# Kernel tuning notes

Hardware: AMD Instinct MI355X
Metric: run time of the kernel (lower is better)

Reference implementation:

```python
"""One inference step of a hybrid streaming encoder trunk (DEPTH layers, parallel head groups).

Each layer: RMSNorm -> ONE combined input projection whose columns are split among three
token-mixer head groups (Conformer convolution group, multi-scale causal pooling group,
RWKV-7 time-mixing group) -> group outputs concatenated -> ONE output projection -> residual;
then RMSNorm -> SwiGLU FFN -> residual. One final RMSNorm.

Inputs:
  x_prompt    (BATCH, SEQ, D_MODEL)        first SEQ frames of BATCH new streams (positions 0..SEQ-1)
  x_sample    (DEC_BATCH, DEC_SEQ, D_MODEL) next frames of DEC_BATCH running streams (positions PAST_LEN..)
  cache_conv  (DEPTH, DEC_BATCH, CONV_WIDTH-1, CONV_DIM)  last 30 depthwise-conv input rows (GLU outputs)
  cache_pool  (DEPTH, DEC_BATCH, POOL_MAX-1, POOL_DIM)    last 15 pooling-group input rows
  state_shift (DEPTH, DEC_BATCH, 1, RWKV_PROJ)           last projected RWKV row (token shift)
  state_wkv   (DEPTH, DEC_BATCH, RWKV_HEADS, HEAD_SIZE, HEAD_SIZE)  WKV-7 matrix state [value, key]
  followed by the weights (leading DEPTH axis, except norm_final).

Returns the tuple
  (y_prompt    (BATCH, SEQ, D_MODEL),
   y_sample    (DEC_BATCH, DEC_SEQ, D_MODEL),
   new_conv_prompt  (DEPTH, BATCH, CONV_WIDTH-1, CONV_DIM),
   new_pool_prompt  (DEPTH, BATCH, POOL_MAX-1, POOL_DIM),
   new_shift_prompt (DEPTH, BATCH, 1, RWKV_PROJ),
   new_wkv_prompt   (DEPTH, BATCH, RWKV_HEADS, HEAD_SIZE, HEAD_SIZE),
   new_conv_sample  (DEPTH, DEC_BATCH, CONV_WIDTH-1, CONV_DIM),
   new_pool_sample  (DEPTH, DEC_BATCH, POOL_MAX-1, POOL_DIM),
   new_shift_sample (DEPTH, DEC_BATCH, 1, RWKV_PROJ),
   new_wkv_sample   (DEPTH, DEC_BATCH, RWKV_HEADS, HEAD_SIZE, HEAD_SIZE))
"""
import jax, jax.numpy as jnp
from jax import lax

D_MODEL = 2048
BATCH = 4
SEQ = 2048
DEPTH = 4
DEC_BATCH = 16
DEC_SEQ = 64
PAST_LEN = 4096


CONV_DIM = D_MODEL // 4
CONV_WIDTH = 31
POOL_DIM = D_MODEL // 4
POOL_WINDOWS = (2, 4, 8, 16)
POOL_GROUPS = len(POOL_WINDOWS)
POOL_GROUP_DIM = POOL_DIM // POOL_GROUPS
POOL_MAX = max(POOL_WINDOWS)
RWKV_DIM = D_MODEL // 2
HEAD_SIZE = 64
RWKV_HEADS = RWKV_DIM // HEAD_SIZE
DECAY_LORA = 64
AAA_LORA = 64
GATE_LORA = 64
RWKV_PROJ = 3 * RWKV_DIM + DECAY_LORA + AAA_LORA + GATE_LORA
MIX_DIM = CONV_DIM + POOL_DIM + RWKV_DIM
IN_PROJ = 2 * CONV_DIM + POOL_DIM + RWKV_PROJ
D_FF = -(-(8 * D_MODEL) // (3 * 256)) * 256

RMS_EPS = 1e-6
LN_EPS = 1e-5
GN_EPS = 64e-5


def rms_norm(x, g):
    xf = x.astype(jnp.float32)
    y = xf * lax.rsqrt(jnp.mean(xf * xf, axis=-1, keepdims=True) + RMS_EPS)
    return (y * g.astype(jnp.float32)).astype(x.dtype)


def conv_mixer(z, hist, conv_w, conv_b, ln_g, ln_b):
    val, gate = jnp.split(z, 2, axis=-1)
    u = val * jax.nn.sigmoid(gate)
    u_pad = jnp.concatenate([hist.astype(u.dtype), u], axis=1)
    h = lax.conv_general_dilated(u_pad, conv_w[:, None, :].astype(u.dtype), window_strides=(1,),
                                 padding='VALID', dimension_numbers=('NWC', 'WIO', 'NWC'),
                                 feature_group_count=CONV_DIM) + conv_b
    hf = h.astype(jnp.float32)
    mu = jnp.mean(hf, axis=-1, keepdims=True)
    var = jnp.mean(jnp.square(hf - mu), axis=-1, keepdims=True)
    hn = (hf - mu) * lax.rsqrt(var + LN_EPS) * ln_g.astype(jnp.float32) + ln_b.astype(jnp.float32)
    out = jax.nn.silu(hn).astype(z.dtype)
    return out, u_pad[:, -(CONV_WIDTH - 1):]


def pool_mixer(p, hist, start_pos, pool_w, pool_scale):
    B, L, _ = p.shape
    p_pad = jnp.concatenate([hist.astype(p.dtype), p], axis=1)
    pf = p_pad.astype(jnp.float32)
    csum = jnp.concatenate([jnp.zeros_like(pf[:, :1]), jnp.cumsum(pf, axis=1)], axis=1)
    end = csum[:, POOL_MAX:]
    pos = start_pos + jnp.arange(L)
    means = []
    for gi, w in enumerate(POOL_WINDOWS):
        sl = slice(gi * POOL_GROUP_DIM, (gi + 1) * POOL_GROUP_DIM)
        begin = csum[:, POOL_MAX - w:POOL_MAX - w + L, sl]
        cnt = jnp.minimum(w, pos + 1).astype(jnp.float32)[None, :, None]
        means.append((end[..., sl] - begin) / cnt)
    d = (jnp.concatenate(means, axis=-1) - pf[:, POOL_MAX - 1:]).astype(p.dtype)
    d = jnp.einsum('blgc,gcd->blgd', d.reshape(B, L, POOL_GROUPS, POOL_GROUP_DIM), pool_w)
    out = d.reshape(B, L, POOL_DIM) * pool_scale
    return out, p_pad[:, -(POOL_MAX - 1):]


def rwkv_mixer(q, shift_prev, wkv_state, mu, w0, w_up, a0, a_up, g_up, k_k, k_a, r_k, gn_g, gn_b):
    B, L, _ = q.shape
    H, N = RWKV_HEADS, HEAD_SIZE
    f32 = jnp.float32
    q_prev = jnp.concatenate([shift_prev.astype(q.dtype), q[:, :-1]], axis=1)
    qs = q + (q_prev - q) * mu
    c0 = 3 * RWKV_DIM
    r, k, v, w_lo, a_lo, g_lo = jnp.split(
        qs, [RWKV_DIM, 2 * RWKV_DIM, c0, c0 + DECAY_LORA, c0 + DECAY_LORA + AAA_LORA], axis=-1)
    w = -jax.nn.softplus(-(w0 + jnp.tanh(w_lo) @ w_up).astype(f32)) - 0.5
    decay = jnp.exp(-jnp.exp(w))
    a = jax.nn.sigmoid((a0 + a_lo @ a_up).astype(f32))
    g = jax.nn.sigmoid(g_lo) @ g_up
    hd = lambda t: t.astype(f32).reshape(B, L, H, N)
    r, k, v, decay, a = hd(r), hd(k), hd(v), hd(decay), hd(a)
    kk = k * k_k.astype(f32).reshape(H, N)
    kk = kk * lax.rsqrt(jnp.maximum(jnp.sum(kk * kk, axis=-1, keepdims=True), 1e-24))
    k = k * (1.0 + (a - 1.0) * k_a.astype(f32).reshape(H, N))

    def step(S, inp):
        r_t, w_t, k_t, v_t, kk_t, a_t = inp
        sa = jnp.einsum('bhij,bhj->bhi', S, -kk_t)
        S = (S * w_t[:, :, None, :] + sa[..., None] * (kk_t * a_t)[:, :, None, :]
             + v_t[..., None] * k_t[:, :, None, :])
        return S, jnp.einsum('bhij,bhj->bhi', S, r_t)

    xs = tuple(jnp.moveaxis(t, 1, 0) for t in (r, decay, k, v, kk, a))
    S_final, y = lax.scan(step, wkv_state.astype(f32), xs)
    y = jnp.moveaxis(y, 0, 1)
    ym = jnp.mean(y, axis=-1, keepdims=True)
    yv = jnp.mean(jnp.square(y - ym), axis=-1, keepdims=True)
    yn = (y - ym) * lax.rsqrt(yv + GN_EPS) * gn_g.astype(f32).reshape(H, N) + gn_b.astype(f32).reshape(H, N)
    bonus = jnp.sum(r * k * r_k.astype(f32), axis=-1, keepdims=True) * v
    out = (yn + bonus).reshape(B, L, RWKV_DIM).astype(q.dtype) * g
    return out, q[:, -1:], S_final


def trunk(x, cache_conv, cache_pool, state_shift, state_wkv, start_pos,
          norm_mix, w_in, conv_w, conv_b, conv_ln_g, conv_ln_b, pool_w, pool_scale,
          shift_mu, decay_w0, decay_up, iclr_a0, iclr_up, gate_up, k_k, k_a, r_k, gn_g, gn_b,
          w_out, norm_ffn, ffn_gate, ffn_up, ffn_down, norm_final):
    conv_list, pool_list, shift_list, wkv_list = [], [], [], []
    for l in range(DEPTH):
        h = rms_norm(x, norm_mix[l])
        z = h @ w_in[l]
        z_conv, z_pool, z_rwkv = jnp.split(z, [2 * CONV_DIM, 2 * CONV_DIM + POOL_DIM], axis=-1)
        o_conv, c_new = conv_mixer(z_conv, cache_conv[l], conv_w[l], conv_b[l], conv_ln_g[l], conv_ln_b[l])
        o_pool, p_new = pool_mixer(z_pool, cache_pool[l], start_pos, pool_w[l], pool_scale[l])
        o_rwkv, s_new, S_new = rwkv_mixer(z_rwkv, state_shift[l], state_wkv[l], shift_mu[l], decay_w0[l],
                                          decay_up[l], iclr_a0[l], iclr_up[l], gate_up[l], k_k[l], k_a[l],
                                          r_k[l], gn_g[l], gn_b[l])
        x = x + jnp.concatenate([o_conv, o_pool, o_rwkv], axis=-1) @ w_out[l]
        h = rms_norm(x, norm_ffn[l])
        x = x + (jax.nn.silu(h @ ffn_gate[l]) * (h @ ffn_up[l])) @ ffn_down[l]
        conv_list.append(c_new)
        pool_list.append(p_new)
        shift_list.append(s_new)
        wkv_list.append(S_new)
    y = rms_norm(x, norm_final)
    return (y, jnp.stack(conv_list), jnp.stack(pool_list), jnp.stack(shift_list), jnp.stack(wkv_list))


def setup_inputs(seed: int = 0) -> dict:
    key = jax.random.key(seed)
    ks = iter(jax.random.split(key, 40))
    nrm = lambda shape, s: jax.random.normal(next(ks), shape, jnp.float32) * s
    uni = lambda shape, lo, hi: jax.random.uniform(next(ks), shape, jnp.float32, lo, hi)
    H, N = RWKV_HEADS, HEAD_SIZE
    return {
        'x_prompt': nrm((BATCH, SEQ, D_MODEL), 1.0),
        'x_sample': nrm((DEC_BATCH, DEC_SEQ, D_MODEL), 1.0),
        'cache_conv': nrm((DEPTH, DEC_BATCH, CONV_WIDTH - 1, CONV_DIM), 0.5),
        'cache_pool': nrm((DEPTH, DEC_BATCH, POOL_MAX - 1, POOL_DIM), 1.0),
        'state_shift': nrm((DEPTH, DEC_BATCH, 1, RWKV_PROJ), 1.0),
        'state_wkv': nrm((DEPTH, DEC_BATCH, H, N, N), 0.5),
        'norm_mix': 1.0 + nrm((DEPTH, D_MODEL), 0.05),
        'w_in': nrm((DEPTH, D_MODEL, IN_PROJ), D_MODEL ** -0.5),
        'conv_w': nrm((DEPTH, CONV_WIDTH, CONV_DIM), CONV_WIDTH ** -0.5),
        'conv_b': nrm((DEPTH, CONV_DIM), 0.02),
        'conv_ln_g': 1.0 + nrm((DEPTH, CONV_DIM), 0.05),
        'conv_ln_b': nrm((DEPTH, CONV_DIM), 0.02),
        'pool_w': nrm((DEPTH, POOL_GROUPS, POOL_GROUP_DIM, POOL_GROUP_DIM), POOL_GROUP_DIM ** -0.5),
        'pool_scale': uni((DEPTH, POOL_DIM), 0.5, 1.5),
        'shift_mu': uni((DEPTH, RWKV_PROJ), 0.0, 1.0),
        'decay_w0': uni((DEPTH, RWKV_DIM), -5.0, 1.0),
        'decay_up': nrm((DEPTH, DECAY_LORA, RWKV_DIM), 0.1),
        'iclr_a0': nrm((DEPTH, RWKV_DIM), 0.1),
        'iclr_up': nrm((DEPTH, AAA_LORA, RWKV_DIM), AAA_LORA ** -0.5),
        'gate_up': nrm((DEPTH, GATE_LORA, RWKV_DIM), GATE_LORA ** -0.5),
        'k_k': 0.85 + nrm((DEPTH, RWKV_DIM), 0.05),
        'k_a': 1.0 + nrm((DEPTH, RWKV_DIM), 0.05),
        'r_k': nrm((DEPTH, H, N), 0.1),
        'gn_g': 1.0 + nrm((DEPTH, RWKV_DIM), 0.05),
        'gn_b': nrm((DEPTH, RWKV_DIM), 0.02),
        'w_out': nrm((DEPTH, MIX_DIM, D_MODEL), MIX_DIM ** -0.5),
        'norm_ffn': 1.0 + nrm((DEPTH, D_MODEL), 0.05),
        'ffn_gate': nrm((DEPTH, D_MODEL, D_FF), D_MODEL ** -0.5),
        'ffn_up': nrm((DEPTH, D_MODEL, D_FF), D_MODEL ** -0.5),
        'ffn_down': nrm((DEPTH, D_FF, D_MODEL), D_FF ** -0.5),
        'norm_final': 1.0 + nrm((D_MODEL,), 0.05),
    }


def reference(x_prompt, x_sample, cache_conv, cache_pool, state_shift, state_wkv,
              norm_mix, w_in, conv_w, conv_b, conv_ln_g, conv_ln_b, pool_w, pool_scale,
              shift_mu, decay_w0, decay_up, iclr_a0, iclr_up, gate_up, k_k, k_a, r_k, gn_g, gn_b,
              w_out, norm_ffn, ffn_gate, ffn_up, ffn_down, norm_final):
    weights = (norm_mix, w_in, conv_w, conv_b, conv_ln_g, conv_ln_b, pool_w, pool_scale,
               shift_mu, decay_w0, decay_up, iclr_a0, iclr_up, gate_up, k_k, k_a, r_k, gn_g, gn_b,
               w_out, norm_ffn, ffn_gate, ffn_up, ffn_down, norm_final)
    bp = x_prompt.shape[0]
    dt = x_prompt.dtype
    zc = jnp.zeros((DEPTH, bp, CONV_WIDTH - 1, CONV_DIM), dt)
    zp = jnp.zeros((DEPTH, bp, POOL_MAX - 1, POOL_DIM), dt)
    zs = jnp.zeros((DEPTH, bp, 1, RWKV_PROJ), dt)
    zw = jnp.zeros((DEPTH, bp, RWKV_HEADS, HEAD_SIZE, HEAD_SIZE), jnp.float32)
    y_prompt, p_conv, p_pool, p_shift, p_wkv = trunk(x_prompt, zc, zp, zs, zw, 0, *weights)
    y_sample, s_conv, s_pool, s_shift, s_wkv = trunk(x_sample, cache_conv, cache_pool, state_shift,
                                                     state_wkv, PAST_LEN, *weights)
    return (y_prompt, y_sample, p_conv, p_pool, p_shift, p_wkv, s_conv, s_pool, s_shift, s_wkv)
```

## Files before the change

### kernel.hip

```cpp
#include <hip/hip_runtime.h>
#include <hip/hip_cooperative_groups.h>
#include <cstdio>
#include <cstdint>
namespace cg = cooperative_groups;

namespace pg8 {
#define PG8_LAS __attribute__((address_space(3)))
typedef unsigned short bf16_t;
typedef short bf16x8 __attribute__((ext_vector_type(8)));
typedef float f32x4 __attribute__((ext_vector_type(4)));
typedef unsigned u32x4 __attribute__((ext_vector_type(4)));
constexpr int BM = 256, BK = 64, HALF = 128, HTB = HALF * BK * 2  , STAGE_BYTES = 8 * HTB, NXCD = 8, WGM = 8;

__host__ __device__ __forceinline__ int lds_byte(int r, int c) { const int st = (r >> 4) * 2 + (c >> 5), rr = r & 15, cc = c & 31, ob = rr * 64 + cc * 2; return st * 1024 + (ob ^ (((ob >> 9) & 1) << 5)); }
__host__ __device__ __forceinline__ void stage_rc(int b, int& R, int& C) { const int st = b / 1024, sb = b % 1024, swz = sb ^ (((sb >> 9) & 1) << 5); R = (st >> 1) * 16 + swz / 64; C = (st & 1) * 32 + (swz % 64) / 2; }
__host__ __device__ __forceinline__ int perm32(int rho) { const int n = rho >> 4, i = rho & 15; return 8 * (i >> 2) + 4 * n + (i & 3); }

struct Unit { int pm, pn, k0, nt, part; };
struct Gemm { const bf16_t* A; const bf16_t* Bt; int M, N, K; };

struct StaticOrder {
    int nM, nN, nwg, G, c, ntfull;
    __host__ __device__ void init(int M, int N, int K, int G_, int c_) { nM = M / BM; nN = N / BM; nwg = nM * nN; G = G_; c = c_; ntfull = K / BK; }
    __host__ __device__ __forceinline__ bool next(int i, Unit& u) const {
        const long L = (long)i * G + c; if (L >= nwg) return false;
        int wgid = (int)L; { const int q = nwg / NXCD, r = nwg % NXCD, xcd = wgid % NXCD, off = wgid / NXCD; wgid = (xcd < r ? xcd * (q + 1) : r * (q + 1) + (xcd - r) * q) + off; }
        const int nig = WGM * nN, gid = wgid / nig, fm = gid * WGM, gsz = (nM - fm) < WGM ? (nM - fm) : WGM;
        u.pm = fm + ((wgid % nig) % gsz); u.pn = (wgid % nig) / gsz; u.k0 = 0; u.nt = ntfull; u.part = -1; return true;
    }
    __device__ __forceinline__ void a_ready(const Unit&) const {}
    __device__ __forceinline__ void done(const Unit&) const {}
};


struct TailOrder {
    int nN, G, c, ntfull;
    __host__ __device__ void init(int N, int K, int G_, int c_) { nN = N / BM; G = G_; c = c_; ntfull = K / BK; }
    __host__ __device__ __forceinline__ bool next(int i, Unit& u) const {
        const int L = i * G + c, nfull = 32 * nN;
        if (L >= nfull + 4 * nN * 8) return false;
        const bool full = L < nfull;
        int wgid = full ? L : 0; { const int q = nfull / NXCD, r = nfull % NXCD, xcd = wgid % NXCD, off = wgid / NXCD; wgid = (xcd < r ? xcd * (q + 1) : r * (q + 1) + (xcd - r) * q) + off; }
        const int nig = WGM * nN, gid = wgid / nig, fm = gid * WGM;
        const int fpm = fm + ((wgid % nig) % WGM), fpn = (wgid % nig) / WGM;
        const int ut = full ? 0 : L - nfull, tile = ut >> 3, ks = ut & 7, base = (ntfull / 8) & ~1, extra = (ntfull - 8 * base) / 2;
        const int tpm = 32 + tile / nN, tpn = tile % nN, tnt = base + (ks < extra ? 2 : 0), tk0 = ks * base + 2 * (ks < extra ? ks : extra);
        Unit r_; r_.pm = full ? fpm : tpm; r_.pn = full ? fpn : tpn; r_.k0 = full ? 0 : tk0; r_.nt = full ? ntfull : tnt; r_.part = full ? -1 : ks;
        u = r_; return true;
    }
    __device__ __forceinline__ void a_ready(const Unit&) const {}
    __device__ __forceinline__ void done(const Unit&) const {}
};

__device__ __forceinline__ unsigned cvt_pk_bf16(float lo, float hi) { unsigned r; asm volatile("v_cvt_pk_bf16_f32 %0, %1, %2" : "=v"(r) : "v"(lo), "v"(hi)); return r; }

struct EpiStoreF32 {
    static constexpr bool PERM = true, AFTER_DRAIN = false;
    float* O; int ldc;
    __device__ __forceinline__ void operator()(const f32x4 (&acc)[2][2][4][2], const Unit& u, int wr, int wc, int fr, int fq) const {
        const int row0 = u.pm * BM + wr * 64 + fr, col0 = u.pn * BM + wc * 32 + 8 * fq;
#pragma unroll
        for (int ai = 0; ai < 2; ++ai)
#pragma unroll
            for (int m = 0; m < 4; ++m) { float* rowp = O + (size_t)(row0 + ai * HALF + m * 16) * ldc + col0;
#pragma unroll
                for (int bj = 0; bj < 2; ++bj) { *(f32x4*)(rowp + bj * HALF) = acc[ai][bj][m][0]; *(f32x4*)(rowp + bj * HALF + 4) = acc[ai][bj][m][1]; } }
    }
};
struct EpiResAdd {
    static constexpr bool PERM = true, AFTER_DRAIN = false;
    float* O; int ldc; float* P;
    __device__ __forceinline__ void operator()(const f32x4 (&acc)[2][2][4][2], const Unit& u, int wr, int wc, int fr, int fq) const {
        const int row0 = u.pm * BM + wr * 64 + fr, col0 = u.pn * BM + wc * 32 + 8 * fq;
        if (u.part < 0) {
#pragma unroll
            for (int ai = 0; ai < 2; ++ai)
#pragma unroll
                for (int m = 0; m < 4; ++m) { float* rowp = O + (size_t)(row0 + ai * HALF + m * 16) * ldc + col0;
#pragma unroll
                    for (int bj = 0; bj < 2; ++bj) {
                        f32x4 a = *(const f32x4*)(rowp + bj * HALF), b = *(const f32x4*)(rowp + bj * HALF + 4);
                        *(f32x4*)(rowp + bj * HALF) = a + acc[ai][bj][m][0]; *(f32x4*)(rowp + bj * HALF + 4) = b + acc[ai][bj][m][1]; } }
        } else {
            float* base = P + (size_t)u.part * 1024 * ldc;
#pragma unroll
            for (int ai = 0; ai < 2; ++ai)
#pragma unroll
                for (int m = 0; m < 4; ++m) { float* rowp = base + (size_t)(row0 - 8192 + ai * HALF + m * 16) * ldc + col0;
#pragma unroll
                    for (int bj = 0; bj < 2; ++bj) { *(f32x4*)(rowp + bj * HALF) = acc[ai][bj][m][0]; *(f32x4*)(rowp + bj * HALF + 4) = acc[ai][bj][m][1]; } }
        }
    }
};
struct EpiSwiGLU {
    static constexpr bool PERM = true, AFTER_DRAIN = false;
    bf16_t* O; int ldc;
    __device__ __forceinline__ void operator()(const f32x4 (&acc)[2][2][4][2], const Unit& u, int wr, int wc, int fr, int fq) const {
        const int row0 = u.pm * BM + wr * 64 + fr, col0 = u.pn * HALF + wc * 32 + 8 * fq;
#pragma unroll
        for (int ai = 0; ai < 2; ++ai)
#pragma unroll
            for (int m = 0; m < 4; ++m) { bf16_t* rowp = O + (size_t)(row0 + ai * HALF + m * 16) * ldc + col0;
                float o[8];
#pragma unroll
                for (int n = 0; n < 2; ++n)
#pragma unroll
                    for (int j = 0; j < 4; ++j) { const float g = acc[ai][0][m][n][j], up = acc[ai][1][m][n][j]; o[n * 4 + j] = g * up * __builtin_amdgcn_rcpf(1.0f + __expf(-g)); }
                u32x4 w; w.x = cvt_pk_bf16(o[0], o[1]); w.y = cvt_pk_bf16(o[2], o[3]); w.z = cvt_pk_bf16(o[4], o[5]); w.w = cvt_pk_bf16(o[6], o[7]);
                *(u32x4*)rowp = w; }
    }
};

template <class Epi, class Sched, bool ALIGN_EPI = false, bool SP2 = false>
__device__ __forceinline__ void gemm_phase(PG8_LAS unsigned char* lds, const Gemm g, const Sched& S, const Epi& E, const int tid) {
    const int wid = __builtin_amdgcn_readfirstlane(tid >> 6), lane = tid & 63, wr = wid >> 2, wc = wid & 3, fr = lane & 15, fq = lane >> 4;
    const int K = g.K;
    unsigned voffA[2], voffB[2];
#pragma unroll
    for (int i = 0; i < 2; ++i) { int R, C; stage_rc(tid * 16 + i * 8192, R, C); const int Rb = Epi::PERM ? ((R & ~31) + perm32(R & 31)) : R;
        voffA[i] = (unsigned)(R * K + C) * 2u; voffB[i] = (unsigned)(Rb * K + C) * 2u; }
    const size_t kstep = (size_t)(BK * 2);
    const size_t hstep = (size_t)HALF * K * 2;
    const size_t tstep = 2 * hstep;
    const unsigned ldsw = (unsigned)wid * 1024u;
    const int aoff = lds_byte(wr * 64 + fr, fq * 8), boff = lds_byte(wc * 32 + fr, fq * 8);
#define PG8_SA(b, h) (((b) * 2 + (h)) * HTB)
#define PG8_SB(b, h) ((4 + (b) * 2 + (h)) * HTB)
#define PG8_STAGE(bufoff, gbase, voff) do { _Pragma("unroll") for (int _i = 0; _i < 2; ++_i) \
        __builtin_amdgcn_global_load_lds((const unsigned*)((const char*)(gbase) + (voff)[_i]), (PG8_LAS unsigned*)(lds + (bufoff) + ldsw + _i * 8192), 16, 0, 0); } while (0)
#define PG8_LDA(dst, b, h) do { _Pragma("unroll") for (int m = 0; m < 4; ++m) _Pragma("unroll") for (int k = 0; k < 2; ++k) dst[m][k] = *(const PG8_LAS bf16x8*)(lds + PG8_SA(b, h) + aoff + m * 2048 + k * 1024); } while (0)
#define PG8_LDB(dst, b, h) do { _Pragma("unroll") for (int n = 0; n < 2; ++n) _Pragma("unroll") for (int k = 0; k < 2; ++k) dst[n][k] = *(const PG8_LAS bf16x8*)(lds + PG8_SB(b, h) + boff + n * 2048 + k * 1024); } while (0)
#define PG8_MMA(ai, bj, At, Bt) do { __builtin_amdgcn_s_setprio(1); _Pragma("unroll") for (int m = 0; m < 4; ++m) _Pragma("unroll") for (int n = 0; n < 2; ++n) _Pragma("unroll") for (int k = 0; k < 2; ++k) \
        acc[ai][bj][m][n] = __builtin_amdgcn_mfma_f32_16x16x32_bf16(Bt[n][k], At[m][k], acc[ai][bj][m][n], 0, 0, 0); __builtin_amdgcn_s_setprio(0); } while (0)
#define PG8_WAIT_V(n) asm volatile("s_waitcnt vmcnt(" #n ")" ::: "memory")
#define PG8_WAIT_L(n) asm volatile("s_waitcnt lgkmcnt(" #n ")" ::: "memory")
#define PG8_BAR __builtin_amdgcn_s_barrier()
#define PG8_SCHED __builtin_amdgcn_sched_barrier(0)
    Unit cur, nxt; int ui = 0;
    if (!S.next(0, cur)) return;
    f32x4 acc[2][2][4][2];
#pragma unroll
    for (int a = 0; a < 2; ++a)
#pragma unroll
        for (int b = 0; b < 2; ++b)
#pragma unroll
            for (int m = 0; m < 4; ++m)
#pragma unroll
                for (int n = 0; n < 2; ++n) acc[a][b][m][n] = (f32x4){0.f, 0.f, 0.f, 0.f};
    bf16x8 At[4][2], B0[2][2], B1[2][2];
    const char* cA = (const char*)g.A + (size_t)cur.pm * tstep + (size_t)cur.k0 * kstep; const char* cB = (const char*)g.Bt + (size_t)cur.pn * tstep + (size_t)cur.k0 * kstep;
    S.a_ready(cur);
    if constexpr (SP2) {
        PG8_STAGE(PG8_SB(0, 0), cB, voffB); PG8_STAGE(PG8_SB(0, 1), cB + hstep, voffB); PG8_STAGE(PG8_SA(0, 0), cA, voffA); PG8_STAGE(PG8_SA(0, 1), cA + hstep, voffA);
        if (wr == 1) PG8_BAR;
        PG8_WAIT_V(2); PG8_BAR;
        PG8_STAGE(PG8_SB(1, 0), cB + kstep, voffB); PG8_STAGE(PG8_SA(1, 0), cA + kstep, voffA); PG8_STAGE(PG8_SB(1, 1), cB + hstep + kstep, voffB);
        PG8_WAIT_V(6); PG8_BAR;
    } else {
        PG8_STAGE(PG8_SB(0, 0), cB, voffB); PG8_STAGE(PG8_SA(0, 0), cA, voffA); PG8_STAGE(PG8_SB(0, 1), cB + hstep, voffB); PG8_STAGE(PG8_SA(0, 1), cA + hstep, voffA);
        if (wr == 1) PG8_BAR;
        PG8_WAIT_V(4); PG8_BAR;
        PG8_STAGE(PG8_SB(1, 0), cB + kstep, voffB); PG8_STAGE(PG8_SA(1, 0), cA + kstep, voffA); PG8_STAGE(PG8_SB(1, 1), cB + hstep + kstep, voffB);
        PG8_WAIT_V(6); PG8_BAR;
    }
    for (;;) {
        const bool has_next = S.next(ui + 1, nxt);
        const char* nA = has_next ? (const char*)g.A + (size_t)nxt.pm * tstep + (size_t)nxt.k0 * kstep : cA; const char* nB = has_next ? (const char*)g.Bt + (size_t)nxt.pn * tstep + (size_t)nxt.k0 * kstep : cB;
        const int nt = cur.nt;
        for (int t = 0; t < nt; t += 2) {
            const bool last = (t == nt - 2);
            const char* a1 = cA + (size_t)(t + 1) * kstep;
            const char* a2 = last ? nA : cA + (size_t)(t + 2) * kstep; const char* b2 = last ? nB : cB + (size_t)(t + 2) * kstep;
            const char* a3 = a2 + kstep; const char* b3 = b2 + kstep;
            if (last && has_next) S.a_ready(nxt);
            if constexpr (SP2) {
            PG8_LDB(B0, 0, 0); PG8_LDB(B1, 0, 1); PG8_SCHED; PG8_LDA(At, 0, 0); PG8_STAGE(PG8_SA(1, 1), a1 + hstep, voffA);
            PG8_WAIT_V(8); PG8_WAIT_L(0); PG8_BAR; PG8_MMA(0, 0, At, B0); PG8_MMA(0, 1, At, B1); PG8_BAR; PG8_SCHED;
            PG8_LDA(At, 0, 1); PG8_STAGE(PG8_SB(0, 0), b2, voffB); PG8_STAGE(PG8_SB(0, 1), b2 + hstep, voffB); PG8_STAGE(PG8_SA(0, 0), a2, voffA);
            PG8_WAIT_V(8); PG8_WAIT_L(0); PG8_BAR; PG8_MMA(1, 0, At, B0); PG8_MMA(1, 1, At, B1); PG8_BAR; PG8_SCHED;
            PG8_LDB(B0, 1, 0); PG8_LDB(B1, 1, 1); PG8_SCHED; PG8_LDA(At, 1, 0); PG8_STAGE(PG8_SA(0, 1), a2 + hstep, voffA);
            PG8_WAIT_V(8); PG8_WAIT_L(0); PG8_BAR; PG8_MMA(0, 0, At, B0); PG8_MMA(0, 1, At, B1); PG8_BAR; PG8_SCHED;
            PG8_LDA(At, 1, 1); PG8_STAGE(PG8_SB(1, 0), b3, voffB); PG8_STAGE(PG8_SB(1, 1), b3 + hstep, voffB); PG8_STAGE(PG8_SA(1, 0), a3, voffA);
            PG8_WAIT_V(8); PG8_WAIT_L(0); PG8_BAR; PG8_MMA(1, 0, At, B0); PG8_MMA(1, 1, At, B1); PG8_BAR; PG8_SCHED;
            } else {
            PG8_LDB(B0, 0, 0); PG8_SCHED; PG8_LDA(At, 0, 0); PG8_STAGE(PG8_SA(1, 1), a1 + hstep, voffA);
            PG8_WAIT_L(8); PG8_BAR; PG8_WAIT_L(0); PG8_MMA(0, 0, At, B0); PG8_BAR; PG8_SCHED;
            PG8_LDB(B1, 0, 1); PG8_STAGE(PG8_SB(0, 0), b2, voffB);
            PG8_BAR; PG8_WAIT_L(0); PG8_MMA(0, 1, At, B1); PG8_BAR;
            PG8_LDA(At, 0, 1); PG8_STAGE(PG8_SA(0, 0), a2, voffA);
            PG8_BAR; PG8_WAIT_L(0); PG8_MMA(1, 0, At, B0); PG8_BAR; PG8_SCHED;
            PG8_STAGE(PG8_SB(0, 1), b2 + hstep, voffB);
            PG8_WAIT_V(6); PG8_BAR; PG8_MMA(1, 1, At, B1); PG8_BAR;
            PG8_LDB(B0, 1, 0); PG8_SCHED; PG8_LDA(At, 1, 0); PG8_STAGE(PG8_SA(0, 1), a2 + hstep, voffA);
            PG8_WAIT_L(8); PG8_BAR; PG8_WAIT_L(0); PG8_MMA(0, 0, At, B0); PG8_BAR; PG8_SCHED;
            PG8_LDB(B1, 1, 1); PG8_STAGE(PG8_SB(1, 0), b3, voffB);
            PG8_BAR; PG8_WAIT_L(0); PG8_MMA(0, 1, At, B1); PG8_BAR;
            PG8_LDA(At, 1, 1); PG8_STAGE(PG8_SA(1, 0), a3, voffA);
            PG8_BAR; PG8_WAIT_L(0); PG8_MMA(1, 0, At, B0); PG8_BAR; PG8_SCHED;
            PG8_STAGE(PG8_SB(1, 1), b3 + hstep, voffB);
            PG8_WAIT_V(6); PG8_BAR; PG8_MMA(1, 1, At, B1); PG8_BAR;
            }
        }
        if constexpr (ALIGN_EPI) { if (wr == 0) PG8_BAR; }
        if constexpr (!Epi::AFTER_DRAIN) { E(acc, cur, wr, wc, fr, fq); S.done(cur); }
        if (!has_next) break;
#pragma unroll
        for (int a = 0; a < 2; ++a)
#pragma unroll
            for (int b = 0; b < 2; ++b)
#pragma unroll
                for (int m = 0; m < 4; ++m)
#pragma unroll
                    for (int n = 0; n < 2; ++n) acc[a][b][m][n] = (f32x4){0.f, 0.f, 0.f, 0.f};
        cur = nxt; cA = nA; cB = nB; ++ui;
        if constexpr (ALIGN_EPI) { if (wr == 1) PG8_BAR; }
    }
    PG8_WAIT_V(0);
    if constexpr (!ALIGN_EPI) { if (wr == 0) PG8_BAR; }
    PG8_BAR;
    if constexpr (Epi::AFTER_DRAIN) { E.fused(acc, cur, wr, wc, fr, fq, lds, wid, lane); S.done(cur); }
#undef PG8_SA
#undef PG8_SB
#undef PG8_STAGE
#undef PG8_LDA
#undef PG8_LDB
#undef PG8_MMA
#undef PG8_WAIT_V
#undef PG8_WAIT_L
#undef PG8_BAR
#undef PG8_SCHED
}
}

#define LAS __attribute__((address_space(3)))
typedef unsigned short bf16;
typedef float f32x4 __attribute__((ext_vector_type(4)));
typedef float f32x2 __attribute__((ext_vector_type(2)));
typedef unsigned u32x4 __attribute__((ext_vector_type(4)));
typedef unsigned u32x2 __attribute__((ext_vector_type(2)));
typedef short bfx8 __attribute__((ext_vector_type(8)));
#define XB_TMO      128
#define XB_XCNT(j)  (256  + 64 * (j))
#define XB_XSUB(j)  (1280 + 64 * (j))
#define XB_XGEN(j)  (2304 + 64 * (j))
#define XB_TOP      3328
#define XB_TOPGEN   3392
#define XCD_BAR_WORDS 3456
#define XB_SPIN_CAP (1u << 18)

__device__ __forceinline__ unsigned xb_ld(unsigned* p)              { return __hip_atomic_load(p, __ATOMIC_RELAXED, __HIP_MEMORY_SCOPE_AGENT); }
__device__ __forceinline__ unsigned xb_add(unsigned* p, unsigned v) { return __hip_atomic_fetch_add(p, v, __ATOMIC_RELAXED, __HIP_MEMORY_SCOPE_AGENT); }
__device__ __forceinline__ unsigned xb_xcc_id() { return (unsigned)__builtin_amdgcn_s_getreg((3 << 11) | 20) & 0xFu; }
#define XB_SPIN(cond, bar) do { unsigned _sp = 0; while (cond) { __builtin_amdgcn_s_sleep(1); \
    if ((++_sp & 255u) == 0u) { if (xb_ld(&(bar)[XB_TMO])) break; if (_sp > XB_SPIN_CAP) { atomicAdd(&(bar)[XB_TMO], 1u); break; } } } } while (0)

struct XcdBarrier {
    unsigned* bar; unsigned x;
    volatile LAS unsigned* st;
};

__device__ __forceinline__ XcdBarrier xcd_barrier_post(unsigned* bar, volatile LAS unsigned* st, int tid) {
    XcdBarrier b; b.bar = bar; b.x = xb_xcc_id(); b.st = st;
    if (tid == 0) (void)xb_add(&bar[XB_XCNT(b.x)], 1u);
    return b;
}
__device__ __forceinline__ void xcd_barrier_complete(unsigned* bar, unsigned x, unsigned& nloc, unsigned& nx) {
    const unsigned G = gridDim.x * gridDim.y * gridDim.z;
    unsigned sum, cnt, mine, sp = 0u;
    for (;;) {
        sum = 0u; cnt = 0u; mine = 0u;
#pragma unroll
        for (unsigned j = 0; j < 16; ++j) { const unsigned c = xb_ld(&bar[XB_XCNT(j)]); sum += c; cnt += (c > 0u) ? 1u : 0u; mine = (j == x) ? c : mine; }
        if (sum == G) break;
        __builtin_amdgcn_s_sleep(1);
        if ((++sp & 255u) == 0u) { if (xb_ld(&bar[XB_TMO])) break; if (sp > XB_SPIN_CAP) { atomicAdd(&bar[XB_TMO], 1u); break; } }
    }
    nloc = mine > 0u ? mine : 1u; nx = cnt > 0u ? cnt : 1u;
}

__device__ __forceinline__ void xcd_barrier(const XcdBarrier& b, int tid) {
    asm volatile("s_waitcnt vmcnt(0)" ::: "memory");
    __syncthreads();
    if (tid == 0) {
        unsigned* bar = b.bar;
        __builtin_amdgcn_s_waitcnt(0);
        unsigned nloc = b.st[0], nx = b.st[1];
        if (nloc == 0u) { xcd_barrier_complete(bar, b.x, nloc, nx); b.st[0] = nloc; b.st[1] = nx; }
        const unsigned old = xb_add(&bar[XB_XSUB(b.x)], 1u);
        const unsigned gen = old / nloc;
        if (old + 1u == (gen + 1u) * nloc) {
            __builtin_amdgcn_fence(__ATOMIC_RELEASE, "agent");
            asm volatile("s_waitcnt vmcnt(0)" ::: "memory");
            const unsigned og = xb_add(&bar[XB_TOP], 1u);
            const unsigned tg = og / nx;
            if (og + 1u == (tg + 1u) * nx) xb_add(&bar[XB_TOPGEN], 1u);
            else XB_SPIN(xb_ld(&bar[XB_TOPGEN]) == tg, bar);
            __builtin_amdgcn_fence(__ATOMIC_ACQUIRE, "agent");
            xb_add(&bar[XB_XGEN(b.x)], 1u);
            asm volatile("s_waitcnt vmcnt(0)" ::: "memory");
        } else {
            XB_SPIN(xb_ld(&bar[XB_XGEN(b.x)]) == gen, bar);
            __builtin_amdgcn_fence(__ATOMIC_ACQUIRE, "agent");
            asm volatile("s_waitcnt vmcnt(0)" ::: "memory");
        }
    }
    __syncthreads();
}

constexpr int NWAVES = 8, NTHR = 512;
constexpr int TP = 8192, TS = 1024, T = 9216, D = 2048, NIN = 4800, NZ = 4864, FF = 5632, NGU = 11264;
constexpr int NH = 16, HS = 64, RD = 1024, RP = 3264, DEPTH = 4;
constexpr int ZQ = 1536;
constexpr float RMS_EPS = 1e-6f, LN_EPS = 1e-5f, GN_EPS = 64e-5f;
constexpr int SCR = 384;
constexpr size_t O_Y = 0;
constexpr size_t O_CONV_P = (size_t)T * D;
constexpr size_t O_POOL_P = O_CONV_P + (size_t)DEPTH * 4 * 30 * 512;
constexpr size_t O_SHIFT_P = O_POOL_P + (size_t)DEPTH * 4 * 15 * 512;
constexpr size_t O_WKV_P = O_SHIFT_P + (size_t)DEPTH * 4 * RP;
constexpr size_t O_CONV_S = O_WKV_P + (size_t)DEPTH * 4 * NH * 4096;
constexpr size_t O_POOL_S = O_CONV_S + (size_t)DEPTH * 16 * 30 * 512;
constexpr size_t O_SHIFT_S = O_POOL_S + (size_t)DEPTH * 16 * 15 * 512;
constexpr size_t O_WKV_S = O_SHIFT_S + (size_t)DEPTH * 16 * RP;
constexpr size_t O_END = O_WKV_S + (size_t)DEPTH * 16 * NH * 4096;
constexpr size_t WS_POOLW = 131072;
constexpr size_t WS_UPS = 262144;
constexpr size_t WS_WIN = 1u << 20;
constexpr size_t WS_WOUT = WS_WIN + (size_t)NZ * D * 2;
constexpr size_t WS_WGU = WS_WOUT + (size_t)D * D * 2;
constexpr size_t WS_WDN = WS_WGU + (size_t)NGU * D * 2;
constexpr size_t WS_X = WS_WDN + (size_t)D * FF * 2;
constexpr size_t WS_XN = WS_X + (size_t)T * D * 4;
constexpr size_t WS_MIX = WS_XN + (size_t)T * D * 2;
constexpr size_t WS_Z = WS_MIX + (size_t)T * D * 2;
constexpr size_t WS_ACT = WS_Z;
constexpr size_t WS_SC = WS_Z + (size_t)T * NZ * 4;
constexpr size_t WS_PART = WS_SC;
constexpr size_t WS_Y = WS_SC + (size_t)T * NH * SCR * 4;
constexpr size_t WS_G = WS_Y + (size_t)T * RD * 4;
constexpr size_t WS_RK = WS_G + (size_t)T * RD * 4;
constexpr int NC = 16, CL = 128;
constexpr size_t WS_PQ = WS_RK + (size_t)T * NH * 4;
constexpr size_t WS_S0 = WS_PQ + (size_t)64 * NC * 2 * 4096 * 4;
constexpr size_t WS_GB = WS_S0 + (size_t)64 * NC * 4096 * 4;
constexpr size_t WS_END = WS_GB + (size_t)TP * RD * 4;
static_assert((size_t)T * FF * 2 <= (size_t)T * NZ * 4, "act overlay fits in z");
constexpr int LDS_BYTES = 147456;

#ifndef REP_PREP
#define REP_PREP 1
#endif
#ifndef REP_POOL
#define REP_POOL 1
#endif
#ifndef REP_CONV
#define REP_CONV 1
#endif
#ifndef REP_P1
#define REP_P1 1
#endif
#ifndef REP_CB
#define REP_CB 1
#endif
#ifndef REP_MIXA
#define REP_MIXA 1
#endif
#ifndef REP_SCAN
#define REP_SCAN 1
#endif
#ifndef REP_POST
#define REP_POST 1
#endif
#ifndef REP_CVT
#define REP_CVT 1
#endif
#ifdef NO_SYNC
#define GSYNC() __syncthreads()
#else
#define GSYNC() do { int w_ = wave0; asm volatile("" : "+s"(w_)); xcd_barrier(xbar, w_ * 64 + (int)__builtin_amdgcn_mbcnt_hi(~0u, __builtin_amdgcn_mbcnt_lo(~0u, (unsigned)launder_v(0)))); } while (0)
#endif
struct Params { const float* in[31]; float* out; unsigned char* ws; };
typedef const __attribute__((address_space(4))) Params* KP;
__device__ __forceinline__ KP kargs() { KP k = (KP)__builtin_amdgcn_kernarg_segment_ptr(); asm volatile("" : "+s"(k)); return k; }
__device__ __forceinline__ int launder_v(int v) { asm volatile("" : "+v"(v)); return v; }
#define PH_BEGIN() KP kp = kargs(); int wave_ = wave0; asm volatile("" : "+s"(wave_)); const int wave = wave_; const int lane = (int)__builtin_amdgcn_mbcnt_hi(~0u, __builtin_amdgcn_mbcnt_lo(~0u, (unsigned)launder_v(0))); const int tid = wave * 64 + lane; \
    const int nb = gridDim.x, bid = blockIdx.x, gw = bid * NWAVES + wave, ngw = nb * NWAVES; unsigned char* const ws = kp->ws; (void)lane; (void)wave; (void)gw; (void)ngw; (void)ws; (void)nb; (void)bid

__device__ __forceinline__ float wave_sum(float v) {
#pragma unroll
    for (int o = 1; o < 64; o <<= 1) v += __shfl_xor(v, o);
    return v;
}
__device__ __forceinline__ unsigned f2bf(float f) { unsigned u = __builtin_bit_cast(unsigned, f); return (u + 0x7fffu + ((u >> 16) & 1u)) >> 16; }
__device__ __forceinline__ unsigned pk2(float lo, float hi) { return f2bf(lo) | (f2bf(hi) << 16); }
__device__ __forceinline__ float sigm(float x) { return 1.0f / (1.0f + __expf(-x)); }

__device__ __forceinline__ void transpose_item(const float* W, int K, int N, bf16* WT, int mode, LAS float* scr, int item, int lane) {
    const int nblk = N / 32, kb = item / nblk, nb = item % nblk, k0 = 64 * kb, n0 = 32 * nb;
    const int drow0 = (mode == 0) ? n0 : ((n0 >> 7) * 256 + (n0 & 127) + (mode == 2 ? 128 : 0));
    float wv[32];
#pragma unroll
    for (int i = 0; i < 32; ++i) { const int kk = 2 * i + (lane >> 5); wv[i] = W[(size_t)(k0 + kk) * N + n0 + (lane & 31)]; }
#pragma unroll
    for (int i = 0; i < 32; ++i) { const int kk = 2 * i + (lane >> 5); scr[kk * 33 + (lane & 31)] = wv[i]; }
    asm volatile("s_waitcnt lgkmcnt(0)" ::: "memory");
    const int c = lane & 7;
#pragma unroll
    for (int j = 0; j < 4; ++j) { const int n = (lane >> 3) + 8 * j; const LAS float* s = scr + (8 * c) * 33 + n;
        u32x4 o; o.x = pk2(s[0 * 33], s[1 * 33]); o.y = pk2(s[2 * 33], s[3 * 33]); o.z = pk2(s[4 * 33], s[5 * 33]); o.w = pk2(s[6 * 33], s[7 * 33]);
        *(u32x4*)(WT + (size_t)(drow0 + n) * K + k0 + 8 * c) = o; }
    asm volatile("s_waitcnt lgkmcnt(0)" ::: "memory");
}
__device__ __forceinline__ void convert_weights(KP kp, int l, LAS unsigned char* lds, int gw, int ngw, int wave, int lane) {
    LAS float* scr = (LAS float*)(lds + wave * 16384);
    unsigned char* ws = kp->ws;
    bf16* WIN = (bf16*)(ws + WS_WIN); bf16* WOUT = (bf16*)(ws + WS_WOUT); bf16* WGU = (bf16*)(ws + WS_WGU); bf16* WDN = (bf16*)(ws + WS_WDN);
    constexpr int I_IN = (D / 64) * (NIN / 32), I_OUT = (D / 64) * (D / 32), I_G = (D / 64) * (FF / 32), I_D = (FF / 64) * (D / 32);
    constexpr int I_P = 4 * 8, I_U = 3 * 32;
    constexpr int NITEMS = I_IN + I_OUT + 2 * I_G + I_D + I_P + I_U;
    for (int it = gw; it < NITEMS; it += ngw) {
        int r = it;
        if (r < I_IN) { transpose_item(kp->in[7] + (size_t)l * D * NIN, D, NIN, WIN, 0, scr, r, lane); continue; } r -= I_IN;
        if (r < I_OUT) { transpose_item(kp->in[25] + (size_t)l * D * D, D, D, WOUT, 0, scr, r, lane); continue; } r -= I_OUT;
        if (r < I_G) { transpose_item(kp->in[27] + (size_t)l * D * FF, D, FF, WGU, 1, scr, r, lane); continue; } r -= I_G;
        if (r < I_G) { transpose_item(kp->in[28] + (size_t)l * D * FF, D, FF, WGU, 2, scr, r, lane); continue; } r -= I_G;
        if (r < I_D) { transpose_item(kp->in[29] + (size_t)l * FF * D, FF, D, WDN, 0, scr, r, lane); continue; } r -= I_D;
        if (r < I_P) { const int g = r >> 3; transpose_item(kp->in[12] + (size_t)((l * 4 + g) * 128) * 128, 128, 128, (bf16*)(ws + WS_POOLW) + (size_t)g * 128 * 128, 0, scr, r & 7, lane); continue; } r -= I_P;
        { const int m = r >> 5; const float* src = (m == 0 ? kp->in[16] : (m == 1 ? kp->in[18] : kp->in[19])) + (size_t)l * 64 * RD;
          transpose_item(src, 64, RD, (bf16*)(ws + WS_UPS) + (size_t)m * RD * 64, 0, scr, r & 31, lane); }
    }
    { const unsigned z = (unsigned)launder_v(0); for (int e = gw * 64 + lane; e < 16384; e += ngw * 64) ((u32x4*)(WIN + (size_t)NIN * D))[e] = (u32x4){z, z, z, z}; }
}
__device__ __forceinline__ void norm_rows(const float* sa, const float* sb, const float* g, float* xcopy, bf16* xn, float* fout, const float* part, int gw, int ngw, int lane) {
    for (int m = gw; m < T; m += ngw) {
        const float* row = (m < TP) ? sa + (size_t)m * D : sb + (size_t)(m - TP) * D;
        f32x4 v[8]; float ss = 0.f;
#pragma unroll
        for (int j = 0; j < 8; ++j) v[j] = ((const f32x4*)row)[lane + 64 * j];
        if (part && m >= TP) {
#pragma unroll
            for (int k = 0; k < 8; ++k)
#pragma unroll
                for (int j = 0; j < 8; ++j) v[j] += ((const f32x4*)(part + ((size_t)k * 1024 + (m - TP)) * D))[lane + 64 * j];
#pragma unroll
            for (int j = 0; j < 8; ++j) ((f32x4*)(const_cast<float*>(sb) + (size_t)(m - TP) * D))[lane + 64 * j] = v[j];
        }
#pragma unroll
        for (int j = 0; j < 8; ++j) ss += (v[j].x * v[j].x + v[j].y * v[j].y) + (v[j].z * v[j].z + v[j].w * v[j].w);
        const float rinv = 1.0f / sqrtf(wave_sum(ss) * (1.0f / D) + RMS_EPS);
#pragma unroll
        for (int j = 0; j < 8; ++j) {
            if (xcopy) ((f32x4*)(xcopy + (size_t)m * D))[lane + 64 * j] = v[j];
            const f32x4 gj = ((const f32x4*)g)[lane + 64 * j];
            const f32x4 y = v[j] * rinv * gj;
            if (xn) { u32x2 o; o.x = pk2(y.x, y.y); o.y = pk2(y.z, y.w); ((u32x2*)(xn + (size_t)m * D))[lane + 64 * j] = o; }
            if (fout) ((f32x4*)(fout + (size_t)m * D))[lane + 64 * j] = y;
        }
    }
}

__device__ __forceinline__ void conv_item(KP kp, int l, int item, LAS float* lds, int tid_in) {
    const int tid = launder_v(tid_in);
    const float* Z = (const float*)(kp->ws + WS_Z); bf16* MIX = (bf16*)(kp->ws + WS_MIX);
    const int t0 = item * 32;
    int s, tau0, Ls; bool prompt;
    if (t0 < TP) { s = t0 >> 11; tau0 = t0 & 2047; Ls = 2048; prompt = true; } else { s = (t0 - TP) >> 6; tau0 = (t0 - TP) & 63; Ls = 64; prompt = false; }
    const int c = tid;
    const float* cw = kp->in[8] + (size_t)l * 31 * 512;
    float w[31];
#pragma unroll
    for (int j = 0; j < 31; ++j) w[j] = cw[j * 512 + c];
    const float bias = kp->in[9][l * 512 + c];
    float acc[32];
#pragma unroll
    for (int i = 0; i < 32; ++i) acc[i] = bias;
    const bool first = (tau0 == 0), lastit = (tau0 + 32 == Ls);
    float* oc = prompt ? kp->out + O_CONV_P + (size_t)((l * 4 + s) * 30) * 512 : kp->out + O_CONV_S + (size_t)((l * 16 + s) * 30) * 512;
    const float* cc = kp->in[2] + (size_t)((l * 16 + s) * 30) * 512;
#pragma unroll
    for (int hf = 0; hf < 2; ++hf) {
        float pv[31], pg[31];
#pragma unroll
        for (int k = 0; k < 31; ++k) { const int ii = hf * 31 + k;
            if (ii < 30 && first) { pv[k] = prompt ? 0.f : cc[ii * 512 + c]; pg[k] = 0.f; }
            else { const float* zr = Z + (size_t)(t0 + ii - 30) * NZ; pv[k] = zr[c]; pg[k] = zr[512 + c]; } }
#pragma unroll
        for (int k = 0; k < 31; ++k) { const int ii = hf * 31 + k;
            const float u = (ii < 30 && first) ? pv[k] : pv[k] * sigm(pg[k]);
            if (ii >= 32 && lastit) oc[(ii - 32) * 512 + c] = u;
#pragma unroll
            for (int oi = 0; oi < 32; ++oi) { const int j = ii - oi; if (j >= 0 && j <= 30) acc[oi] += w[j] * u; }
        }
    }
#pragma unroll
    for (int oi = 0; oi < 32; ++oi) lds[oi * 512 + c] = acc[oi];
    __syncthreads();
    const int wave = tid >> 6, lane = tid & 63;
    const f32x4 g0 = *(const f32x4*)(kp->in[10] + l * 512 + lane * 8), g1 = *(const f32x4*)(kp->in[10] + l * 512 + lane * 8 + 4);
    const f32x4 b0 = *(const f32x4*)(kp->in[11] + l * 512 + lane * 8), b1 = *(const f32x4*)(kp->in[11] + l * 512 + lane * 8 + 4);
#pragma unroll
    for (int q = 0; q < 4; ++q) {
        const int oi = wave * 4 + q;
        f32x4 a = *(const LAS f32x4*)(lds + oi * 512 + lane * 8), b = *(const LAS f32x4*)(lds + oi * 512 + lane * 8 + 4);
        const float mean = wave_sum((a.x + a.y) + (a.z + a.w) + (b.x + b.y) + (b.z + b.w)) * (1.0f / 512.0f);
        a = a - mean; b = b - mean;
        const float var = wave_sum((a.x * a.x + a.y * a.y) + (a.z * a.z + a.w * a.w) + (b.x * b.x + b.y * b.y) + (b.z * b.z + b.w * b.w)) * (1.0f / 512.0f);
        const float rstd = 1.0f / sqrtf(var + LN_EPS);
        a = a * rstd * g0 + b0; b = b * rstd * g1 + b1;
        float o[8] = {a.x, a.y, a.z, a.w, b.x, b.y, b.z, b.w};
#pragma unroll
        for (int k = 0; k < 8; ++k) o[k] = o[k] * sigm(o[k]);
        u32x4 wv; wv.x = pk2(o[0], o[1]); wv.y = pk2(o[2], o[3]); wv.z = pk2(o[4], o[5]); wv.w = pk2(o[6], o[7]);
        *(u32x4*)(MIX + (size_t)(t0 + oi) * D + lane * 8) = wv;
    }
    __syncthreads();
}
__device__ __forceinline__ void pool_item(KP kp, int l, int item, LAS unsigned char* ldsb, int tid_in) {
    const int tid = launder_v(tid_in);
    const float* Z = (const float*)(kp->ws + WS_Z); bf16* MIX = (bf16*)(kp->ws + WS_MIX);
    LAS float* pp = (LAS float*)ldsb;
    LAS bf16* db = (LAS bf16*)(ldsb + 47 * 512 * 4);
    const int t0 = item * 32;
    int s, tau0, Ls; bool prompt;
    if (t0 < TP) { s = t0 >> 11; tau0 = t0 & 2047; Ls = 2048; prompt = true; } else { s = (t0 - TP) >> 6; tau0 = (t0 - TP) & 63; Ls = 64; prompt = false; }
    const int c = tid;
    const bool first = (tau0 == 0), lastit = (tau0 + 32 == Ls);
    float* op = prompt ? kp->out + O_POOL_P + (size_t)((l * 4 + s) * 15) * 512 : kp->out + O_POOL_S + (size_t)((l * 16 + s) * 15) * 512;
    const float* cp = kp->in[3] + (size_t)((l * 16 + s) * 15) * 512;
#pragma unroll 16
    for (int ii = 0; ii < 47; ++ii) {
        float val;
        if (ii < 15 && first) val = prompt ? 0.f : cp[ii * 512 + c];
        else val = Z[(size_t)(t0 + ii - 15) * NZ + 1024 + c];
        pp[ii * 512 + c] = val;
        if (ii >= 32 && lastit) op[(ii - 32) * 512 + c] = val;
    }
    const int gi = c >> 7, w = 2 << gi;
    for (int oi = 0; oi < 32; ++oi) {
        float sum = 0.f;
        for (int k = 0; k < w; ++k) sum += pp[(oi + 15 - k) * 512 + c];
        const int cnt = prompt ? min(w, tau0 + oi + 1) : w;
        const float d = sum / (float)cnt - pp[(oi + 15) * 512 + c];
        db[oi * 520 + c] = (bf16)f2bf(d);
    }
    __syncthreads();
    const int lane = tid & 63, wave = tid >> 6, n16 = lane & 15, q = lane >> 4, g = wave >> 1, nh = wave & 1;
    const bf16* WT = (const bf16*)(kp->ws + WS_POOLW) + (size_t)g * 128 * 128;
    bfx8 Bf[4][4];
#pragma unroll
    for (int nt = 0; nt < 4; ++nt)
#pragma unroll
        for (int ks = 0; ks < 4; ++ks) Bf[nt][ks] = *(const bfx8*)(WT + (size_t)(nh * 64 + nt * 16 + n16) * 128 + ks * 32 + q * 8);
    float scale[4];
#pragma unroll
    for (int nt = 0; nt < 4; ++nt) scale[nt] = kp->in[13][l * 512 + g * 128 + nh * 64 + nt * 16 + n16];
#pragma unroll
    for (int mt = 0; mt < 2; ++mt) {
        bfx8 Af[4];
#pragma unroll
        for (int ks = 0; ks < 4; ++ks) Af[ks] = *(const LAS bfx8*)(db + (mt * 16 + n16) * 520 + g * 128 + ks * 32 + q * 8);
        f32x4 acc[4];
#pragma unroll
        for (int nt = 0; nt < 4; ++nt) { acc[nt] = (f32x4){0.f, 0.f, 0.f, 0.f};
#pragma unroll
            for (int ks = 0; ks < 4; ++ks) acc[nt] = __builtin_amdgcn_mfma_f32_16x16x32_bf16(Af[ks], Bf[nt][ks], acc[nt], 0, 0, 0); }
#pragma unroll
        for (int nt = 0; nt < 4; ++nt)
#pragma unroll
            for (int r = 0; r < 4; ++r) MIX[(size_t)(t0 + mt * 16 + 4 * q + r) * D + 512 + g * 128 + nh * 64 + nt * 16 + n16] = (bf16)f2bf(acc[nt][r] * scale[nt]);
    }
    __syncthreads();
}
__device__ __forceinline__ float rowsum16(float v) { v += __shfl_xor(v, 1); v += __shfl_xor(v, 2); v += __shfl_xor(v, 4); v += __shfl_xor(v, 8); return v; }
__device__ __forceinline__ void prep_item(KP kp, int l, int item, LAS unsigned char* ldsb, int tid_in) {
    const int tid = launder_v(tid_in);
    const float* Z = (const float*)(kp->ws + WS_Z);
    float* SC = (float*)(kp->ws + WS_SC); float* G = (float*)(kp->ws + WS_G); float* RK = (float*)(kp->ws + WS_RK);
    const bf16* UPT = (const bf16*)(kp->ws + WS_UPS);
    LAS bf16* lo = (LAS bf16*)ldsb;
    const int t0 = item * 16;
    int s, tau0, Ls; bool prompt;
    if (t0 < TP) { s = t0 >> 11; tau0 = t0 & 2047; Ls = 2048; prompt = true; } else { s = (t0 - TP) >> 6; tau0 = (t0 - TP) & 63; Ls = 64; prompt = false; }
    const float* mu = kp->in[14] + (size_t)l * RP;
    const float* ssh = kp->in[4] + (size_t)(l * 16 + s) * RP;
    for (int e = tid; e < 16 * 192; e += NTHR) {
        const int tok = e / 192, col = e % 192, zc = 3072 + col, t = t0 + tok, tau = tau0 + tok;
        const float qv = Z[(size_t)t * NZ + ZQ + zc];
        const float qp = tau > 0 ? Z[(size_t)(t - 1) * NZ + ZQ + zc] : (prompt ? 0.f : ssh[zc]);
        const float qs = qv + (qp - qv) * mu[zc];
        const float val = col < 64 ? tanhf(qs) : (col < 128 ? qs : sigm(qs));
        lo[((col >> 6) * 16 + tok) * 72 + (col & 63)] = (bf16)f2bf(val);
    }
    __syncthreads();
    const int lane = tid & 63, wave = tid >> 6, n16 = lane & 15, q = lane >> 4;
#pragma unroll 1
    for (int hh = 0; hh < 2; ++hh) {
        const int h = wave * 2 + hh;
        f32x4 acc[3][4];
#pragma unroll
        for (int m = 0; m < 3; ++m) {
            bfx8 Af[2], Bf[4][2];
#pragma unroll
            for (int ks = 0; ks < 2; ++ks) Af[ks] = *(const LAS bfx8*)(lo + (m * 16 + n16) * 72 + ks * 32 + q * 8);
#pragma unroll
            for (int i = 0; i < 4; ++i)
#pragma unroll
                for (int ks = 0; ks < 2; ++ks) Bf[i][ks] = *(const bfx8*)(UPT + (size_t)(m * RD + h * 64 + i * 16 + n16) * 64 + ks * 32 + q * 8);
#pragma unroll
            for (int i = 0; i < 4; ++i) { acc[m][i] = (f32x4){0.f, 0.f, 0.f, 0.f};
#pragma unroll
                for (int ks = 0; ks < 2; ++ks) acc[m][i] = __builtin_amdgcn_mfma_f32_16x16x32_bf16(Af[ks], Bf[i][ks], acc[m][i], 0, 0, 0); }
        }
        float mur[4], muk[4], muv[4], w0c[4], a0c[4], kkc[4], kac[4], rkc[4], sr[4], sk[4], sv[4];
#pragma unroll
        for (int i = 0; i < 4; ++i) { const int c = h * 64 + i * 16 + n16;
            mur[i] = mu[c]; muk[i] = mu[RD + c]; muv[i] = mu[2 * RD + c];
            w0c[i] = kp->in[15][l * RD + c]; a0c[i] = kp->in[17][l * RD + c]; kkc[i] = kp->in[20][l * RD + c]; kac[i] = kp->in[21][l * RD + c]; rkc[i] = kp->in[22][l * RD + c];
            sr[i] = prompt ? 0.f : ssh[c]; sk[i] = prompt ? 0.f : ssh[RD + c]; sv[i] = prompt ? 0.f : ssh[2 * RD + c]; }
#pragma unroll
        for (int r = 0; r < 4; ++r) {
            const int tok = 4 * q + r, t = t0 + tok, tau = tau0 + tok;
            const float* zr = Z + (size_t)t * NZ + ZQ;
            float rv[4], kv[4], vv[4], av[4], dv[4], kk[4];
            float skk = 0.f;
#pragma unroll
            for (int i = 0; i < 4; ++i) { const int c = h * 64 + i * 16 + n16;
                float rr = zr[c], k = zr[RD + c], v = zr[2 * RD + c];
                float pr, pk, pv;
                if (tau > 0) { pr = zr[c - NZ]; pk = zr[RD + c - NZ]; pv = zr[2 * RD + c - NZ]; } else { pr = sr[i]; pk = sk[i]; pv = sv[i]; }
                rr += (pr - rr) * mur[i]; k += (pk - k) * muk[i]; v += (pv - v) * muv[i];
                const float xw = -(w0c[i] + acc[0][i][r]);
                const float sp = fmaxf(xw, 0.f) + log1pf(expf(-fabsf(xw)));
                dv[i] = expf(-expf(-sp - 0.5f));
                av[i] = sigm(a0c[i] + acc[1][i][r]);
                rv[i] = rr; kv[i] = k; vv[i] = v; kk[i] = k * kkc[i]; skk += kk[i] * kk[i];
                G[(size_t)t * RD + c] = acc[2][i][r];
                }
            skk = rowsum16(skk);
            const float rinv = 1.0f / sqrtf(fmaxf(skk, 1e-24f));
            float srk = 0.f;
#pragma unroll
            for (int i = 0; i < 4; ++i) {
                const float kkn = kk[i] * rinv, kpv = kv[i] * (1.0f + (av[i] - 1.0f) * kac[i]), bb = kkn * av[i];
                srk += rv[i] * kpv * rkc[i];
                float* sc = SC + ((size_t)t * NH + h) * SCR + i * 16 + n16;
                sc[0] = dv[i]; sc[64] = kkn; sc[128] = bb; sc[192] = kpv; sc[256] = rv[i]; sc[320] = vv[i];
            }
            srk = rowsum16(srk);
            if (n16 == 0) RK[t * NH + h] = srk;
            __builtin_amdgcn_sched_barrier(0);
        }
    }
    if (tau0 + 16 == Ls) {
        float* osh = prompt ? kp->out + O_SHIFT_P + (size_t)(l * 4 + s) * RP : kp->out + O_SHIFT_S + (size_t)(l * 16 + s) * RP;
        const float* zr = Z + (size_t)(t0 + 15) * NZ + ZQ;
        for (int e = tid; e < RP; e += NTHR) osh[e] = zr[e];
    }
    __syncthreads();
}

__device__ __forceinline__ void sc_issue(f32x4 (&r)[4], const LAS f32x4* o, int c) {
    if (c < 4) {
#pragma unroll
        for (int i = 0; i < 4; ++i) r[i] = o[16 + 4 * c + i];
    } else { const int j = c - 4; r[0] = o[j]; r[1] = o[32 + j]; r[2] = o[48 + j]; r[3] = o[64 + j]; }
}
template <int MODE>
__device__ __forceinline__ void scan_run(const float* SC, int tg0, int nsteps, int h, LAS float* wl  , int lane,
                                         const float* Sinit, float* Y, float* GB, float* Sout, float* PQout) {
    constexpr int GS = 4, NCH = 20;
    f32x2 S[32];
    f32x2 P[(MODE == 3) ? 32 : 1];
    if (MODE == 3) {
        const int ln = launder_v(lane);
#pragma unroll
        for (int j = 0; j < 32; ++j) { S[j] = (f32x2){0.f, 0.f}; P[j] = (f32x2){(2 * j == ln) ? 1.f : 0.f, (2 * j + 1 == ln) ? 1.f : 0.f}; }
    } else {
#pragma unroll
        for (int j = 0; j < 16; ++j) { const f32x4 v = ((const f32x4*)(Sinit + lane * 64))[j]; S[2 * j] = (f32x2){v.x, v.y}; S[2 * j + 1] = (f32x2){v.z, v.w}; }
    }
#define SC_STAGE(g, buf) do { _Pragma("unroll") for (int s_ = 0; s_ < GS; ++s_) { const float* rec_ = SC + ((size_t)(tg0 + (g) * GS + s_) * NH + h) * SCR + lane; \
        _Pragma("unroll") for (int k_ = 0; k_ < 6; ++k_) __builtin_amdgcn_global_load_lds((const unsigned*)(rec_ + k_ * 64), (LAS unsigned*)(wl + ((buf) * GS + s_) * SCR + k_ * 64), 4, 0, 0); } } while (0)
    SC_STAGE(0, 0);
    const int ngroups = nsteps / GS;
    for (int g = 0; g < ngroups; ++g) {
        asm volatile("s_waitcnt vmcnt(0)" ::: "memory");
        if (g + 1 < ngroups) SC_STAGE(g + 1, (g + 1) & 1);
        const LAS float* wb = wl + (g & 1) * GS * SCR;
        f32x4 R[4][4];
#pragma unroll
        for (int q = 0; q < 3; ++q) sc_issue(R[q & 3], (const LAS f32x4*)(wb + (q / NCH) * SCR), q % NCH);
        __builtin_amdgcn_sched_barrier(0);
#pragma unroll
        for (int s = 0; s < GS; ++s) {
            f32x2 d2a = (f32x2){0.f, 0.f}, y2a = (f32x2){0.f, 0.f};
            f32x2 e2a = (f32x2){0.f, 0.f}, g2a = (f32x2){0.f, 0.f};
            f32x2 sa2 = (f32x2){0.f, 0.f}, sp2 = (f32x2){0.f, 0.f};
            const float vs = wb[s * SCR + 320 + lane];
            const f32x2 v2 = (f32x2){vs, vs};
#pragma unroll
            for (int c = 0; c < NCH; ++c) {
                const int q = s * NCH + c, qn = q + 3;
                if (qn < GS * NCH) sc_issue(R[qn & 3], (const LAS f32x4*)(wb + (qn / NCH) * SCR), qn % NCH);
                __builtin_amdgcn_sched_barrier(0);
                f32x4 (&r)[4] = R[q & 3];
                if (c < 4) {
#pragma unroll
                    for (int i = 0; i < 4; ++i) { const int j = 4 * c + i; d2a += S[2 * j] * (f32x2){r[i].x, r[i].y}; d2a += S[2 * j + 1] * (f32x2){r[i].z, r[i].w};
                        if (MODE == 3) { e2a += P[2 * j] * (f32x2){r[i].x, r[i].y}; e2a += P[2 * j + 1] * (f32x2){r[i].z, r[i].w}; } }
                    if (c == 3) { const f32x2 d2 = d2a; const float sa = -(d2.x + d2.y); sa2 = (f32x2){sa, sa};
                        if (MODE == 3) { const f32x2 e2 = e2a; const float sp = -(e2.x + e2.y); sp2 = (f32x2){sp, sp}; } }
                } else {
                    const int j = c - 4;
                    f32x2 t0 = v2 * (f32x2){r[2].x, r[2].y}; t0 = sa2 * (f32x2){r[1].x, r[1].y} + t0; S[2 * j] = S[2 * j] * (f32x2){r[0].x, r[0].y} + t0;
                    f32x2 t1 = v2 * (f32x2){r[2].z, r[2].w}; t1 = sa2 * (f32x2){r[1].z, r[1].w} + t1; S[2 * j + 1] = S[2 * j + 1] * (f32x2){r[0].z, r[0].w} + t1;
                    y2a += S[2 * j] * (f32x2){r[3].x, r[3].y}; y2a += S[2 * j + 1] * (f32x2){r[3].z, r[3].w};
                    if (MODE == 3) {
                        const f32x2 u0 = sp2 * (f32x2){r[1].x, r[1].y}, u1 = sp2 * (f32x2){r[1].z, r[1].w};
                        P[2 * j] = P[2 * j] * (f32x2){r[0].x, r[0].y} + u0; P[2 * j + 1] = P[2 * j + 1] * (f32x2){r[0].z, r[0].w} + u1;
                        g2a += P[2 * j] * (f32x2){r[3].x, r[3].y}; g2a += P[2 * j + 1] * (f32x2){r[3].z, r[3].w};
                    }
                }
                __builtin_amdgcn_sched_barrier(0);
            }
            { const f32x2 y2 = y2a; Y[(size_t)(tg0 + g * GS + s) * RD + h * 64 + lane] = y2.x + y2.y; }
            if (MODE == 3) { const f32x2 g2 = g2a; GB[(size_t)(tg0 + g * GS + s) * RD + h * 64 + lane] = g2.x + g2.y; }
        }
        asm volatile("s_waitcnt lgkmcnt(0)" ::: "memory");
    }
#undef SC_STAGE
    if (MODE == 3) {
#pragma unroll
        for (int j = 0; j < 16; ++j) { ((f32x4*)PQout)[j * 64 + lane] = (f32x4){P[2 * j].x, P[2 * j].y, P[2 * j + 1].x, P[2 * j + 1].y};
                                       ((f32x4*)(PQout + 4096))[j * 64 + lane] = (f32x4){S[2 * j].x, S[2 * j].y, S[2 * j + 1].x, S[2 * j + 1].y}; }
    } else {
#pragma unroll
        for (int j = 0; j < 16; ++j) ((f32x4*)(Sout + lane * 64))[j] = (f32x4){S[2 * j].x, S[2 * j].y, S[2 * j + 1].x, S[2 * j + 1].y};
    }
}
template <int NMT>
__device__ __forceinline__ void ypost_task(KP kp, int l, const float* S0q  , int tg0, int h, int lane) {
    const float* GB = (const float*)(kp->ws + WS_GB); const float* Y = (const float*)(kp->ws + WS_Y); const float* SC = (const float*)(kp->ws + WS_SC);
    const float* G = (const float*)(kp->ws + WS_G); const float* RK = (const float*)(kp->ws + WS_RK); bf16* MIX = (bf16*)(kp->ws + WS_MIX);
    const int n = lane & 15, kq = lane >> 4;
    float Bv[4][16];
    if (S0q) {
#pragma unroll
        for (int nt = 0; nt < 4; ++nt)
#pragma unroll
            for (int ks = 0; ks < 16; ++ks) Bv[nt][ks] = S0q[(size_t)(ks * 64 + nt * 16 + n) * 4 + kq];
    }
    float gng[4], gnb[4];
#pragma unroll
    for (int nt = 0; nt < 4; ++nt) { gng[nt] = kp->in[23][l * RD + h * 64 + nt * 16 + n]; gnb[nt] = kp->in[24][l * RD + h * 64 + nt * 16 + n]; }
#pragma unroll 1
    for (int mt = 0; mt < NMT; ++mt) {
        const int tb = tg0 + mt * 16;
        float Av[16];
        if (S0q) { const float* grow = GB + (size_t)(tb + n) * RD + h * 64 + kq;
#pragma unroll
            for (int ks = 0; ks < 16; ++ks) Av[ks] = grow[ks * 4]; }
        f32x4 acc[4]; float vv[4][4], gg[4][4], rk[4];
#pragma unroll
        for (int r = 0; r < 4; ++r) { const int t = tb + 4 * kq + r; rk[r] = RK[t * NH + h];
#pragma unroll
            for (int nt = 0; nt < 4; ++nt) { acc[nt][r] = Y[(size_t)t * RD + h * 64 + nt * 16 + n]; vv[nt][r] = SC[((size_t)t * NH + h) * SCR + 320 + nt * 16 + n]; gg[nt][r] = G[(size_t)t * RD + h * 64 + nt * 16 + n]; } }
        if (S0q) {
#pragma unroll
            for (int ks = 0; ks < 16; ++ks)
#pragma unroll
                for (int nt = 0; nt < 4; ++nt) acc[nt] = __builtin_amdgcn_mfma_f32_16x16x4f32(Av[ks], Bv[nt][ks], acc[nt], 0, 0, 0);
        }
#pragma unroll
        for (int r = 0; r < 4; ++r) {
            const int t = tb + 4 * kq + r;
            const float mean = rowsum16((acc[0][r] + acc[1][r]) + (acc[2][r] + acc[3][r])) * (1.0f / 64.0f);
            float d[4], qq = 0.f;
#pragma unroll
            for (int nt = 0; nt < 4; ++nt) { d[nt] = acc[nt][r] - mean; qq += d[nt] * d[nt]; }
            const float rstd = 1.0f / sqrtf(rowsum16(qq) * (1.0f / 64.0f) + GN_EPS);
#pragma unroll
            for (int nt = 0; nt < 4; ++nt) { const float o = ((d[nt] * rstd * gng[nt] + gnb[nt]) + rk[r] * vv[nt][r]) * gg[nt][r];
                MIX[(size_t)t * D + 1024 + h * 64 + nt * 16 + n] = (bf16)f2bf(o); }
        }
    }
}
__device__ __forceinline__ void combine_chain(const float* PQ, float* S0, float* Sfin, LAS unsigned char* lds, int tid, int wave, int lane) {
    LAS f32x4* pl = (LAS f32x4*)lds;
    LAS f32x4* xch = (LAS f32x4*)(lds + 16384);
    f32x2 S[32];
#pragma unroll
    for (int j = 0; j < 32; ++j) S[j] = (f32x2){0.f, 0.f};
    const int n4a = 2 * wave, n4b = 2 * wave + 1;
    const f32x4* Pc = (const f32x4*)PQ;
    f32x4 p0 = Pc[tid], p1 = Pc[tid + 512];
    for (int c = 0; c < NC; ++c) {
        const f32x4* Qc = (const f32x4*)(PQ + (size_t)(c * 2 + 1) * 4096);
        pl[tid] = p0; pl[tid + 512] = p1;
        f32x4 na = Qc[n4a * 64 + lane], nb = Qc[n4b * 64 + lane];
        if (c + 1 < NC) { const f32x4* Pn = (const f32x4*)(PQ + (size_t)((c + 1) * 2) * 4096); p0 = Pn[tid]; p1 = Pn[tid + 512]; }
        __syncthreads();
        f32x2 a0 = (f32x2){na.x, na.y}, a1 = (f32x2){na.z, na.w}, b0 = (f32x2){nb.x, nb.y}, b1 = (f32x2){nb.z, nb.w};
#pragma unroll
        for (int j = 0; j < 32; ++j) {
            const f32x4 pa0 = pl[n4a * 64 + 2 * j], pb0 = pl[n4b * 64 + 2 * j], pa1 = pl[n4a * 64 + 2 * j + 1], pb1 = pl[n4b * 64 + 2 * j + 1];
            const f32x2 s0 = (f32x2){S[j].x, S[j].x}, s1 = (f32x2){S[j].y, S[j].y};
            a0 += s0 * (f32x2){pa0.x, pa0.y}; a1 += s0 * (f32x2){pa0.z, pa0.w}; b0 += s0 * (f32x2){pb0.x, pb0.y}; b1 += s0 * (f32x2){pb0.z, pb0.w};
            a0 += s1 * (f32x2){pa1.x, pa1.y}; a1 += s1 * (f32x2){pa1.z, pa1.w}; b0 += s1 * (f32x2){pb1.x, pb1.y}; b1 += s1 * (f32x2){pb1.z, pb1.w};
            if ((j & 1) == 1) __builtin_amdgcn_sched_barrier(0);
        }
        na = (f32x4){a0.x, a0.y, a1.x, a1.y}; nb = (f32x4){b0.x, b0.y, b1.x, b1.y};
        if (c + 1 < NC) {
            xch[n4a * 64 + lane] = na; xch[n4b * 64 + lane] = nb;
            f32x4* So = (f32x4*)(S0 + (size_t)(c + 1) * 4096);
            So[n4a * 64 + lane] = na; So[n4b * 64 + lane] = nb;
            __syncthreads();
#pragma unroll
            for (int j = 0; j < 16; ++j) { const f32x4 v = xch[j * 64 + lane]; S[2 * j] = (f32x2){v.x, v.y}; S[2 * j + 1] = (f32x2){v.z, v.w}; }
        } else {
            *(f32x4*)(Sfin + lane * 64 + 8 * wave) = na; *(f32x4*)(Sfin + lane * 64 + 8 * wave + 4) = nb;
        }
        __syncthreads();
    }
}
__device__ __forceinline__ void post_rows(KP kp, int l, int gw, int ngw, int lane) {
    const float* SC = (const float*)(kp->ws + WS_SC); const float* Y = (const float*)(kp->ws + WS_Y); const float* G = (const float*)(kp->ws + WS_G); const float* RK = (const float*)(kp->ws + WS_RK);
    bf16* MIX = (bf16*)(kp->ws + WS_MIX);
    for (int it = gw; it < T * NH; it += ngw) {
        const int t = it >> 4, h = it & 15, c = h * 64 + lane;
        const float y = Y[(size_t)t * RD + c];
        const float mean = wave_sum(y) * (1.0f / 64.0f);
        const float d = y - mean;
        const float var = wave_sum(d * d) * (1.0f / 64.0f);
        const float yn = d * (1.0f / sqrtf(var + GN_EPS)) * kp->in[23][l * RD + c] + kp->in[24][l * RD + c];
        const float v = SC[((size_t)t * NH + h) * SCR + 320 + lane];
        const float o = (yn + RK[it] * v) * G[(size_t)t * RD + c];
        MIX[(size_t)t * D + 1024 + c] = (bf16)f2bf(o);
    }
}

__global__ void __launch_bounds__(NTHR, 2) fwd_mega(Params p) {
    extern __shared__ __attribute__((aligned(16))) unsigned char lds_raw[];
    LAS unsigned char* lds = (LAS unsigned char*)lds_raw;
    const int wave0 = __builtin_amdgcn_readfirstlane((int)threadIdx.x >> 6);
    volatile LAS unsigned* MISC = (volatile LAS unsigned*)(lds + 131072);
    if (threadIdx.x < 16) MISC[threadIdx.x] = 0u;
    __syncthreads();
    const XcdBarrier xbar = xcd_barrier_post((unsigned*)p.ws + 4096, MISC, (int)threadIdx.x);
    cg::this_grid().sync();

#pragma unroll 1
    for (int l = 0; l < DEPTH; ++l) {
        for (int rep = 0; rep < REP_CVT; ++rep) { PH_BEGIN();
#ifndef NO_CVT
          convert_weights(kp, l, lds, gw, ngw, wave, lane);
#endif
#ifndef NO_NORM
          float* X = (float*)(ws + WS_X); bf16* XN = (bf16*)(ws + WS_XN);
          if (l == 0) norm_rows(kp->in[0], kp->in[1], kp->in[6], X, XN, nullptr, nullptr, gw, ngw, lane);
          else norm_rows(X, X + (size_t)TP * D, kp->in[6] + l * D, nullptr, XN, nullptr, (const float*)(ws + WS_PART), gw, ngw, lane);
#endif
        }
        GSYNC();
#ifndef NO_GEMM1
        { PH_BEGIN(); pg8::Gemm g{(const bf16*)(ws + WS_XN), (const bf16*)(ws + WS_WIN), T, NZ, D}; pg8::StaticOrder S; S.init(T, NZ, D, nb, bid); pg8::EpiStoreF32 E{(float*)(ws + WS_Z), NZ};
          pg8::gemm_phase<pg8::EpiStoreF32, pg8::StaticOrder, true, true>(lds, g, S, E, tid); }
#endif
        GSYNC();
        for (int rep = 0; rep < REP_MIXA; ++rep) { PH_BEGIN();
          if (rep) __syncthreads();
          for (int it = bid; it < 1152; it += nb) {
#ifndef NO_PREP
            if (it < 576) _Pragma("unroll 1") for (int r_ = 0; r_ < REP_PREP; ++r_) prep_item(kp, l, it, lds, tid);
#endif
#ifndef NO_POOL
            if (it >= 576 && it < 864) _Pragma("unroll 1") for (int r_ = 0; r_ < REP_POOL; ++r_) pool_item(kp, l, it - 576, lds, tid);
#endif
#ifndef NO_CONV
            if (it >= 864) _Pragma("unroll 1") for (int r_ = 0; r_ < REP_CONV; ++r_) conv_item(kp, l, it - 864, (LAS float*)lds, tid);
#endif
          }
        }
        GSYNC();
#ifndef NO_SCAN
        for (int rep = 0; rep < REP_SCAN; ++rep) {
        if (rep) GSYNC();
        for (int rp = 0; rp < REP_P1; ++rp) { PH_BEGIN();
            const float* SC = (const float*)(ws + WS_SC); float* Y = (float*)(ws + WS_Y); float* PQ = (float*)(ws + WS_PQ); float* GB = (float*)(ws + WS_GB);
            LAS float* wl = (LAS float*)(lds + wave * 12288);
            for (int task = wave * nb + bid; task < 64 * NC + 256; task += NWAVES * nb) {
                if (task < 64 * NC) {
                    const int ch = task / NC, c = task % NC, s = ch >> 4, h = ch & 15;
                    scan_run<3>(SC, s * 2048 + c * CL, CL, h, wl, lane, nullptr, Y, GB, nullptr, PQ + (size_t)((ch * NC + c) * 2) * 4096);
                } else {
                    const int ch = task - 64 * NC, b = ch >> 4, h = ch & 15;
                    scan_run<1>(SC, TP + b * 64, 64, h, wl, lane, kp->in[5] + (size_t)((l * 16 + b) * NH + h) * 4096, Y, nullptr, kp->out + O_WKV_S + (size_t)((l * 16 + b) * NH + h) * 4096, nullptr);
                }
            }
        }
        GSYNC();
        for (int rp = 0; rp < REP_CB; ++rp) { PH_BEGIN();
            for (int ch = bid; ch < 64; ch += nb) { const int s = ch >> 4, h = ch & 15;
                combine_chain((const float*)(ws + WS_PQ) + (size_t)ch * NC * 2 * 4096, (float*)(ws + WS_S0) + (size_t)ch * NC * 4096, kp->out + O_WKV_P + (size_t)((l * 4 + s) * NH + h) * 4096, lds, tid, wave, lane); }
        }
        GSYNC();
        { PH_BEGIN();
            const float* S0 = (const float*)(ws + WS_S0);
            for (int u = wave * nb + bid; u < 2048 + 256; u += NWAVES * nb) {
                if (u < 2048) { const int task = u >> 1, hf = u & 1, ch = task / NC, c = task % NC, s = ch >> 4, h = ch & 15;
                    ypost_task<4>(kp, l, c == 0 ? nullptr : S0 + (size_t)(ch * NC + c) * 4096, s * 2048 + c * CL + hf * 64, h, lane); }
                else { const int ch = u - 2048, b = ch >> 4, h = ch & 15; ypost_task<4>(kp, l, nullptr, TP + b * 64, h, lane); }
            }
        }
        }
#endif
        GSYNC();
#ifndef NO_GEMM2
        { PH_BEGIN(); pg8::Gemm g{(const bf16*)(ws + WS_MIX), (const bf16*)(ws + WS_WOUT), T, D, D}; pg8::TailOrder S; S.init(D, D, nb, bid); pg8::EpiResAdd E{(float*)(ws + WS_X), D, (float*)(ws + WS_PART)};
          pg8::gemm_phase<pg8::EpiResAdd, pg8::TailOrder, true, true>(lds, g, S, E, tid); }
#endif
        GSYNC();
#ifndef NO_NORM
        { PH_BEGIN(); float* X = (float*)(ws + WS_X); norm_rows(X, X + (size_t)TP * D, kp->in[26] + l * D, nullptr, (bf16*)(ws + WS_XN), nullptr, (const float*)(ws + WS_PART), gw, ngw, lane); }
#endif
        GSYNC();
#ifndef NO_GEMM3
        { PH_BEGIN(); pg8::Gemm g{(const bf16*)(ws + WS_XN), (const bf16*)(ws + WS_WGU), T, NGU, D}; pg8::StaticOrder S; S.init(T, NGU, D, nb, bid); pg8::EpiSwiGLU E{(bf16*)(ws + WS_ACT), FF};
          pg8::gemm_phase<pg8::EpiSwiGLU, pg8::StaticOrder, true, true>(lds, g, S, E, tid); }
#endif
        GSYNC();
#ifndef NO_GEMM4
        { PH_BEGIN(); pg8::Gemm g{(const bf16*)(ws + WS_ACT), (const bf16*)(ws + WS_WDN), T, D, FF}; pg8::TailOrder S; S.init(D, FF, nb, bid); pg8::EpiResAdd E{(float*)(ws + WS_X), D, (float*)(ws + WS_PART)};
          pg8::gemm_phase<pg8::EpiResAdd, pg8::TailOrder, true, true>(lds, g, S, E, tid); }
#endif
        GSYNC();
    }
#ifndef NO_NORM
    { PH_BEGIN(); float* X = (float*)(ws + WS_X); norm_rows(X, X + (size_t)TP * D, kp->in[30], nullptr, nullptr, kp->out + O_Y, (const float*)(ws + WS_PART), gw, ngw, lane); }
#endif
}

extern "C" void kernel_launch(void* const* d_in, const int* in_sizes, int n_in, void* d_out, int out_size, void* d_ws, size_t ws_size, hipStream_t stream) {
    static int grid = 0;
    if (grid == 0) {
        if (n_in != 31 || (size_t)out_size != O_END || ws_size < WS_END) { fprintf(stderr, "kernel_launch: unexpected shapes: n_in %d out %d ws %zu (need %zu)\n", n_in, out_size, ws_size, (size_t)WS_END); grid = -1; return; }
        int dev = 0, cus = 0, per_cu = 0;
        hipGetDevice(&dev);
        hipDeviceGetAttribute(&cus, hipDeviceAttributeMultiprocessorCount, dev);
        if (hipFuncSetAttribute((const void*)fwd_mega, hipFuncAttributeMaxDynamicSharedMemorySize, LDS_BYTES) != hipSuccess) { fprintf(stderr, "kernel_launch: hipFuncSetAttribute failed\n"); grid = -1; return; }
        hipOccupancyMaxActiveBlocksPerMultiprocessor(&per_cu, (const void*)fwd_mega, NTHR, LDS_BYTES);
        (void)hipGetLastError();
        if (per_cu < 1) { fprintf(stderr, "kernel_launch: occupancy query says %d blocks per CU\n", per_cu); per_cu = 1; }
        grid = cus * 1;
    }
    if (grid < 0) return;
    Params p{};
    for (int i = 0; i < 31; ++i) p.in[i] = (const float*)d_in[i];
    p.out = (float*)d_out; p.ws = (unsigned char*)d_ws;
    if (hipMemsetAsync(d_ws, 0, 65536, stream) != hipSuccess) { fprintf(stderr, "kernel_launch: memset failed\n"); return; }
    void* args[] = {&p};
    hipError_t e = hipLaunchCooperativeKernel((const void*)fwd_mega, dim3(grid), dim3(NTHR), args, LDS_BYTES, stream);
    if (e != hipSuccess) fprintf(stderr, "cooperative launch failed: %s (grid %d)\n", hipGetErrorString(e), grid);
}
```

Baseline: 6.188 ms.

## Store input-projection output as bf16 and retile RWKV scan records for wide loads

The first GEMM epilogue now writes the combined projection Z as bf16 instead of fp32, which halves its store and reload traffic. The conv, pool and RWKV prep consumers are rewritten to read bf16, and several of them now batch their loads into registers before computing. The per-token scan records are re-laid out in groups of four tokens, so the scan stages them into LDS with 16-byte global_load_lds instead of 4-byte ones. Repetition macros for profiling are also added, the workspace overlays are reshuffled, and rounding Z to bf16 may cost some accuracy.

```diff
diff --git a/kernel.hip b/kernel.hip
--- a/kernel.hip
+++ b/kernel.hip
@@ -34,10 +34,10 @@
 
 
 struct TailOrder {
-    int nN, G, c, ntfull;
-    __host__ __device__ void init(int N, int K, int G_, int c_) { nN = N / BM; G = G_; c = c_; ntfull = K / BK; }
+    int nN, G, c, ntfull, skip;
+    __host__ __device__ void init(int N, int K, int G_, int c_, int skip_ = 0) { nN = N / BM; G = G_; c = c_; ntfull = K / BK; skip = skip_; }
     __host__ __device__ __forceinline__ bool next(int i, Unit& u) const {
-        const int L = i * G + c, nfull = 32 * nN;
+        const int nfull = 32 * nN, L = i * G + c + skip * nfull;
         if (L >= nfull + 4 * nN * 8) return false;
         const bool full = L < nfull;
         int wgid = full ? L : 0; { const int q = nfull / NXCD, r = nfull % NXCD, xcd = wgid % NXCD, off = wgid / NXCD; wgid = (xcd < r ? xcd * (q + 1) : r * (q + 1) + (xcd - r) * q) + off; }
@@ -54,17 +54,19 @@
 
 __device__ __forceinline__ unsigned cvt_pk_bf16(float lo, float hi) { unsigned r; asm volatile("v_cvt_pk_bf16_f32 %0, %1, %2" : "=v"(r) : "v"(lo), "v"(hi)); return r; }
 
-struct EpiStoreF32 {
+struct EpiStoreBf16 {
     static constexpr bool PERM = true, AFTER_DRAIN = false;
-    float* O; int ldc;
+    bf16_t* O; int ldc;
     __device__ __forceinline__ void operator()(const f32x4 (&acc)[2][2][4][2], const Unit& u, int wr, int wc, int fr, int fq) const {
         const int row0 = u.pm * BM + wr * 64 + fr, col0 = u.pn * BM + wc * 32 + 8 * fq;
 #pragma unroll
         for (int ai = 0; ai < 2; ++ai)
 #pragma unroll
-            for (int m = 0; m < 4; ++m) { float* rowp = O + (size_t)(row0 + ai * HALF + m * 16) * ldc + col0;
-#pragma unroll
-                for (int bj = 0; bj < 2; ++bj) { *(f32x4*)(rowp + bj * HALF) = acc[ai][bj][m][0]; *(f32x4*)(rowp + bj * HALF + 4) = acc[ai][bj][m][1]; } }
+            for (int m = 0; m < 4; ++m) { bf16_t* rowp = O + (size_t)(row0 + ai * HALF + m * 16) * ldc + col0;
+#pragma unroll
+                for (int bj = 0; bj < 2; ++bj) { const f32x4 v0 = acc[ai][bj][m][0], v1 = acc[ai][bj][m][1];
+                    u32x4 w; w.x = cvt_pk_bf16(v0[0], v0[1]); w.y = cvt_pk_bf16(v0[2], v0[3]); w.z = cvt_pk_bf16(v1[0], v1[1]); w.w = cvt_pk_bf16(v1[2], v1[3]);
+                    *(u32x4*)(rowp + bj * HALF) = w; } }
     }
 };
 struct EpiResAdd {
@@ -334,8 +336,8 @@
 constexpr size_t WS_MIX = WS_XN + (size_t)T * D * 2;
 constexpr size_t WS_Z = WS_MIX + (size_t)T * D * 2;
 constexpr size_t WS_ACT = WS_Z;
-constexpr size_t WS_SC = WS_Z + (size_t)T * NZ * 4;
-constexpr size_t WS_PART = WS_SC;
+constexpr size_t WS_SC = WS_Z + (size_t)T * NZ * 2;
+constexpr size_t WS_PART = WS_SC + (32u << 20);
 constexpr size_t WS_Y = WS_SC + (size_t)T * NH * SCR * 4;
 constexpr size_t WS_G = WS_Y + (size_t)T * RD * 4;
 constexpr size_t WS_RK = WS_G + (size_t)T * RD * 4;
@@ -344,9 +346,27 @@
 constexpr size_t WS_S0 = WS_PQ + (size_t)64 * NC * 2 * 4096 * 4;
 constexpr size_t WS_GB = WS_S0 + (size_t)64 * NC * 4096 * 4;
 constexpr size_t WS_END = WS_GB + (size_t)TP * RD * 4;
-static_assert((size_t)T * FF * 2 <= (size_t)T * NZ * 4, "act overlay fits in z");
+static_assert(WS_ACT + (size_t)T * FF * 2 <= WS_PART && WS_PART + (size_t)8 * 1024 * D * 4 <= WS_Y, "act / partial overlays");
 constexpr int LDS_BYTES = 147456;
 
+#ifndef REP_CVTW
+#define REP_CVTW 1
+#endif
+#ifndef REP_YP
+#define REP_YP 1
+#endif
+#ifndef REP_G1
+#define REP_G1 1
+#endif
+#ifndef REP_N2
+#define REP_N2 1
+#endif
+#ifndef REP_T4
+#define REP_T4 1
+#endif
+#ifndef REP_G3
+#define REP_G3 1
+#endif
 #ifndef REP_PREP
 #define REP_PREP 1
 #endif
@@ -379,6 +399,7 @@
 #else
 #define GSYNC() do { int w_ = wave0; asm volatile("" : "+s"(w_)); xcd_barrier(xbar, w_ * 64 + (int)__builtin_amdgcn_mbcnt_hi(~0u, __builtin_amdgcn_mbcnt_lo(~0u, (unsigned)launder_v(0)))); } while (0)
 #endif
+__host__ __device__ __forceinline__ size_t sc_off(int t, int h) { return ((size_t)(((t >> 2) * NH + h) * 4 + (t & 3))) * SCR; }
 struct Params { const float* in[31]; float* out; unsigned char* ws; };
 typedef const __attribute__((address_space(4))) Params* KP;
 __device__ __forceinline__ KP kargs() { KP k = (KP)__builtin_amdgcn_kernarg_segment_ptr(); asm volatile("" : "+s"(k)); return k; }
@@ -393,6 +414,7 @@
 }
 __device__ __forceinline__ unsigned f2bf(float f) { unsigned u = __builtin_bit_cast(unsigned, f); return (u + 0x7fffu + ((u >> 16) & 1u)) >> 16; }
 __device__ __forceinline__ unsigned pk2(float lo, float hi) { return f2bf(lo) | (f2bf(hi) << 16); }
+__device__ __forceinline__ float bf2f(bf16 v) { return __builtin_bit_cast(float, (unsigned)v << 16); }
 __device__ __forceinline__ float sigm(float x) { return 1.0f / (1.0f + __expf(-x)); }
 
 __device__ __forceinline__ void transpose_item(const float* W, int K, int N, bf16* WT, int mode, LAS float* scr, int item, int lane) {
@@ -461,7 +483,7 @@
 
 __device__ __forceinline__ void conv_item(KP kp, int l, int item, LAS float* lds, int tid_in) {
     const int tid = launder_v(tid_in);
-    const float* Z = (const float*)(kp->ws + WS_Z); bf16* MIX = (bf16*)(kp->ws + WS_MIX);
+    const bf16* Z = (const bf16*)(kp->ws + WS_Z); bf16* MIX = (bf16*)(kp->ws + WS_MIX);
     const int t0 = item * 32;
     int s, tau0, Ls; bool prompt;
     if (t0 < TP) { s = t0 >> 11; tau0 = t0 & 2047; Ls = 2048; prompt = true; } else { s = (t0 - TP) >> 6; tau0 = (t0 - TP) & 63; Ls = 64; prompt = false; }
@@ -483,7 +505,7 @@
 #pragma unroll
         for (int k = 0; k < 31; ++k) { const int ii = hf * 31 + k;
             if (ii < 30 && first) { pv[k] = prompt ? 0.f : cc[ii * 512 + c]; pg[k] = 0.f; }
-            else { const float* zr = Z + (size_t)(t0 + ii - 30) * NZ; pv[k] = zr[c]; pg[k] = zr[512 + c]; } }
+            else { const bf16* zr = Z + (size_t)(t0 + ii - 30) * NZ; pv[k] = bf2f(zr[c]); pg[k] = bf2f(zr[512 + c]); } }
 #pragma unroll
         for (int k = 0; k < 31; ++k) { const int ii = hf * 31 + k;
             const float u = (ii < 30 && first) ? pv[k] : pv[k] * sigm(pg[k]);
@@ -517,7 +539,7 @@
 }
 __device__ __forceinline__ void pool_item(KP kp, int l, int item, LAS unsigned char* ldsb, int tid_in) {
     const int tid = launder_v(tid_in);
-    const float* Z = (const float*)(kp->ws + WS_Z); bf16* MIX = (bf16*)(kp->ws + WS_MIX);
+    const bf16* Z = (const bf16*)(kp->ws + WS_Z); bf16* MIX = (bf16*)(kp->ws + WS_MIX);
     LAS float* pp = (LAS float*)ldsb;
     LAS bf16* db = (LAS bf16*)(ldsb + 47 * 512 * 4);
     const int t0 = item * 32;
@@ -527,13 +549,18 @@
     const bool first = (tau0 == 0), lastit = (tau0 + 32 == Ls);
     float* op = prompt ? kp->out + O_POOL_P + (size_t)((l * 4 + s) * 15) * 512 : kp->out + O_POOL_S + (size_t)((l * 16 + s) * 15) * 512;
     const float* cp = kp->in[3] + (size_t)((l * 16 + s) * 15) * 512;
-#pragma unroll 16
-    for (int ii = 0; ii < 47; ++ii) {
-        float val;
-        if (ii < 15 && first) val = prompt ? 0.f : cp[ii * 512 + c];
-        else val = Z[(size_t)(t0 + ii - 15) * NZ + 1024 + c];
-        pp[ii * 512 + c] = val;
-        if (ii >= 32 && lastit) op[(ii - 32) * 512 + c] = val;
+    {
+        float pvl[47];
+#pragma unroll
+        for (int ii = 0; ii < 47; ++ii) {
+            if (ii < 15 && first) pvl[ii] = prompt ? 0.f : cp[ii * 512 + c];
+            else pvl[ii] = bf2f(Z[(size_t)(t0 + ii - 15) * NZ + 1024 + c]);
+        }
+#pragma unroll
+        for (int ii = 0; ii < 47; ++ii) {
+            pp[ii * 512 + c] = pvl[ii];
+            if (ii >= 32 && lastit) op[(ii - 32) * 512 + c] = pvl[ii];
+        }
     }
     const int gi = c >> 7, w = 2 << gi;
     for (int oi = 0; oi < 32; ++oi) {
@@ -574,7 +601,7 @@
 __device__ __forceinline__ float rowsum16(float v) { v += __shfl_xor(v, 1); v += __shfl_xor(v, 2); v += __shfl_xor(v, 4); v += __shfl_xor(v, 8); return v; }
 __device__ __forceinline__ void prep_item(KP kp, int l, int item, LAS unsigned char* ldsb, int tid_in) {
     const int tid = launder_v(tid_in);
-    const float* Z = (const float*)(kp->ws + WS_Z);
+    const bf16* Z = (const bf16*)(kp->ws + WS_Z);
     float* SC = (float*)(kp->ws + WS_SC); float* G = (float*)(kp->ws + WS_G); float* RK = (float*)(kp->ws + WS_RK);
     const bf16* UPT = (const bf16*)(kp->ws + WS_UPS);
     LAS bf16* lo = (LAS bf16*)ldsb;
@@ -583,13 +610,18 @@
     if (t0 < TP) { s = t0 >> 11; tau0 = t0 & 2047; Ls = 2048; prompt = true; } else { s = (t0 - TP) >> 6; tau0 = (t0 - TP) & 63; Ls = 64; prompt = false; }
     const float* mu = kp->in[14] + (size_t)l * RP;
     const float* ssh = kp->in[4] + (size_t)(l * 16 + s) * RP;
-    for (int e = tid; e < 16 * 192; e += NTHR) {
-        const int tok = e / 192, col = e % 192, zc = 3072 + col, t = t0 + tok, tau = tau0 + tok;
-        const float qv = Z[(size_t)t * NZ + ZQ + zc];
-        const float qp = tau > 0 ? Z[(size_t)(t - 1) * NZ + ZQ + zc] : (prompt ? 0.f : ssh[zc]);
-        const float qs = qv + (qp - qv) * mu[zc];
-        const float val = col < 64 ? tanhf(qs) : (col < 128 ? qs : sigm(qs));
-        lo[((col >> 6) * 16 + tok) * 72 + (col & 63)] = (bf16)f2bf(val);
+    {
+        float qv[6], qp[6], mq[6];
+#pragma unroll
+        for (int k = 0; k < 6; ++k) { const int e = tid + k * NTHR, tok = e / 192, col = e % 192, zc = 3072 + col, t = t0 + tok, tau = tau0 + tok;
+            qv[k] = bf2f(Z[(size_t)t * NZ + ZQ + zc]);
+            qp[k] = tau > 0 ? bf2f(Z[(size_t)(t - 1) * NZ + ZQ + zc]) : (prompt ? 0.f : ssh[zc]);
+            mq[k] = mu[zc]; }
+#pragma unroll
+        for (int k = 0; k < 6; ++k) { const int e = tid + k * NTHR, tok = e / 192, col = e % 192;
+            const float qs = qv[k] + (qp[k] - qv[k]) * mq[k];
+            const float val = col < 64 ? tanhf(qs) : (col < 128 ? qs : sigm(qs));
+            lo[((col >> 6) * 16 + tok) * 72 + (col & 63)] = (bf16)f2bf(val); }
     }
     __syncthreads();
     const int lane = tid & 63, wave = tid >> 6, n16 = lane & 15, q = lane >> 4;
@@ -617,18 +649,25 @@
             mur[i] = mu[c]; muk[i] = mu[RD + c]; muv[i] = mu[2 * RD + c];
             w0c[i] = kp->in[15][l * RD + c]; a0c[i] = kp->in[17][l * RD + c]; kkc[i] = kp->in[20][l * RD + c]; kac[i] = kp->in[21][l * RD + c]; rkc[i] = kp->in[22][l * RD + c];
             sr[i] = prompt ? 0.f : ssh[c]; sk[i] = prompt ? 0.f : ssh[RD + c]; sv[i] = prompt ? 0.f : ssh[2 * RD + c]; }
+        float zc_[4][4][3], zp_[4][4][3];
 #pragma unroll
         for (int r = 0; r < 4; ++r) {
             const int tok = 4 * q + r, t = t0 + tok, tau = tau0 + tok;
-            const float* zr = Z + (size_t)t * NZ + ZQ;
+            const bf16* zr = Z + (size_t)t * NZ + ZQ;
+#pragma unroll
+            for (int i = 0; i < 4; ++i) { const int c = h * 64 + i * 16 + n16;
+                zc_[r][i][0] = bf2f(zr[c]); zc_[r][i][1] = bf2f(zr[RD + c]); zc_[r][i][2] = bf2f(zr[2 * RD + c]);
+                if (tau > 0) { zp_[r][i][0] = bf2f(zr[c - NZ]); zp_[r][i][1] = bf2f(zr[RD + c - NZ]); zp_[r][i][2] = bf2f(zr[2 * RD + c - NZ]); } else { zp_[r][i][0] = sr[i]; zp_[r][i][1] = sk[i]; zp_[r][i][2] = sv[i]; } }
+        }
+#pragma unroll
+        for (int r = 0; r < 4; ++r) {
+            const int tok = 4 * q + r, t = t0 + tok;
             float rv[4], kv[4], vv[4], av[4], dv[4], kk[4];
             float skk = 0.f;
 #pragma unroll
             for (int i = 0; i < 4; ++i) { const int c = h * 64 + i * 16 + n16;
-                float rr = zr[c], k = zr[RD + c], v = zr[2 * RD + c];
-                float pr, pk, pv;
-                if (tau > 0) { pr = zr[c - NZ]; pk = zr[RD + c - NZ]; pv = zr[2 * RD + c - NZ]; } else { pr = sr[i]; pk = sk[i]; pv = sv[i]; }
-                rr += (pr - rr) * mur[i]; k += (pk - k) * muk[i]; v += (pv - v) * muv[i];
+                float rr = zc_[r][i][0], k = zc_[r][i][1], v = zc_[r][i][2];
+                rr += (zp_[r][i][0] - rr) * mur[i]; k += (zp_[r][i][1] - k) * muk[i]; v += (zp_[r][i][2] - v) * muv[i];
                 const float xw = -(w0c[i] + acc[0][i][r]);
                 const float sp = fmaxf(xw, 0.f) + log1pf(expf(-fabsf(xw)));
                 dv[i] = expf(-expf(-sp - 0.5f));
@@ -643,18 +682,17 @@
             for (int i = 0; i < 4; ++i) {
                 const float kkn = kk[i] * rinv, kpv = kv[i] * (1.0f + (av[i] - 1.0f) * kac[i]), bb = kkn * av[i];
                 srk += rv[i] * kpv * rkc[i];
-                float* sc = SC + ((size_t)t * NH + h) * SCR + i * 16 + n16;
+                float* sc = SC + sc_off(t, h) + i * 16 + n16;
                 sc[0] = dv[i]; sc[64] = kkn; sc[128] = bb; sc[192] = kpv; sc[256] = rv[i]; sc[320] = vv[i];
             }
             srk = rowsum16(srk);
             if (n16 == 0) RK[t * NH + h] = srk;
-            __builtin_amdgcn_sched_barrier(0);
         }
     }
     if (tau0 + 16 == Ls) {
         float* osh = prompt ? kp->out + O_SHIFT_P + (size_t)(l * 4 + s) * RP : kp->out + O_SHIFT_S + (size_t)(l * 16 + s) * RP;
-        const float* zr = Z + (size_t)(t0 + 15) * NZ + ZQ;
-        for (int e = tid; e < RP; e += NTHR) osh[e] = zr[e];
+        const bf16* zr = Z + (size_t)(t0 + 15) * NZ + ZQ;
+        for (int e = tid; e < RP; e += NTHR) osh[e] = bf2f(zr[e]);
     }
     __syncthreads();
 }
@@ -679,8 +717,8 @@
 #pragma unroll
         for (int j = 0; j < 16; ++j) { const f32x4 v = ((const f32x4*)(Sinit + lane * 64))[j]; S[2 * j] = (f32x2){v.x, v.y}; S[2 * j + 1] = (f32x2){v.z, v.w}; }
     }
-#define SC_STAGE(g, buf) do { _Pragma("unroll") for (int s_ = 0; s_ < GS; ++s_) { const float* rec_ = SC + ((size_t)(tg0 + (g) * GS + s_) * NH + h) * SCR + lane; \
-        _Pragma("unroll") for (int k_ = 0; k_ < 6; ++k_) __builtin_amdgcn_global_load_lds((const unsigned*)(rec_ + k_ * 64), (LAS unsigned*)(wl + ((buf) * GS + s_) * SCR + k_ * 64), 4, 0, 0); } } while (0)
+#define SC_STAGE(g, buf) do { const float* rec_ = SC + sc_off(tg0 + (g) * GS, h) + lane * 4; \
+        _Pragma("unroll") for (int k_ = 0; k_ < 6; ++k_) __builtin_amdgcn_global_load_lds((const unsigned*)(rec_ + k_ * 256), (LAS unsigned*)(wl + (buf) * GS * SCR + k_ * 256), 16, 0, 0); } while (0)
     SC_STAGE(0, 0);
     const int ngroups = nsteps / GS;
     for (int g = 0; g < ngroups; ++g) {
@@ -764,7 +802,7 @@
 #pragma unroll
         for (int r = 0; r < 4; ++r) { const int t = tb + 4 * kq + r; rk[r] = RK[t * NH + h];
 #pragma unroll
-            for (int nt = 0; nt < 4; ++nt) { acc[nt][r] = Y[(size_t)t * RD + h * 64 + nt * 16 + n]; vv[nt][r] = SC[((size_t)t * NH + h) * SCR + 320 + nt * 16 + n]; gg[nt][r] = G[(size_t)t * RD + h * 64 + nt * 16 + n]; } }
+            for (int nt = 0; nt < 4; ++nt) { acc[nt][r] = Y[(size_t)t * RD + h * 64 + nt * 16 + n]; vv[nt][r] = SC[sc_off(t, h) + 320 + nt * 16 + n]; gg[nt][r] = G[(size_t)t * RD + h * 64 + nt * 16 + n]; } }
         if (S0q) {
 #pragma unroll
             for (int ks = 0; ks < 16; ++ks)
@@ -823,22 +861,6 @@
         __syncthreads();
     }
 }
-__device__ __forceinline__ void post_rows(KP kp, int l, int gw, int ngw, int lane) {
-    const float* SC = (const float*)(kp->ws + WS_SC); const float* Y = (const float*)(kp->ws + WS_Y); const float* G = (const float*)(kp->ws + WS_G); const float* RK = (const float*)(kp->ws + WS_RK);
-    bf16* MIX = (bf16*)(kp->ws + WS_MIX);
-    for (int it = gw; it < T * NH; it += ngw) {
-        const int t = it >> 4, h = it & 15, c = h * 64 + lane;
-        const float y = Y[(size_t)t * RD + c];
-        const float mean = wave_sum(y) * (1.0f / 64.0f);
-        const float d = y - mean;
-        const float var = wave_sum(d * d) * (1.0f / 64.0f);
-        const float yn = d * (1.0f / sqrtf(var + GN_EPS)) * kp->in[23][l * RD + c] + kp->in[24][l * RD + c];
-        const float v = SC[((size_t)t * NH + h) * SCR + 320 + lane];
-        const float o = (yn + RK[it] * v) * G[(size_t)t * RD + c];
-        MIX[(size_t)t * D + 1024 + c] = (bf16)f2bf(o);
-    }
-}
-
 __global__ void __launch_bounds__(NTHR, 2) fwd_mega(Params p) {
     extern __shared__ __attribute__((aligned(16))) unsigned char lds_raw[];
     LAS unsigned char* lds = (LAS unsigned char*)lds_raw;
@@ -853,7 +875,7 @@
     for (int l = 0; l < DEPTH; ++l) {
         for (int rep = 0; rep < REP_CVT; ++rep) { PH_BEGIN();
 #ifndef NO_CVT
-          convert_weights(kp, l, lds, gw, ngw, wave, lane);
+          _Pragma("unroll 1") for (int rc = 0; rc < REP_CVTW; ++rc) convert_weights(kp, l, lds, gw, ngw, wave, lane);
 #endif
 #ifndef NO_NORM
           float* X = (float*)(ws + WS_X); bf16* XN = (bf16*)(ws + WS_XN);
@@ -863,8 +885,8 @@
         }
         GSYNC();
 #ifndef NO_GEMM1
-        { PH_BEGIN(); pg8::Gemm g{(const bf16*)(ws + WS_XN), (const bf16*)(ws + WS_WIN), T, NZ, D}; pg8::StaticOrder S; S.init(T, NZ, D, nb, bid); pg8::EpiStoreF32 E{(float*)(ws + WS_Z), NZ};
-          pg8::gemm_phase<pg8::EpiStoreF32, pg8::StaticOrder, true, true>(lds, g, S, E, tid); }
+        _Pragma("unroll 1") for (int rg = 0; rg < REP_G1; ++rg) { PH_BEGIN(); pg8::Gemm g{(const bf16*)(ws + WS_XN), (const bf16*)(ws + WS_WIN), T, NZ, D}; pg8::StaticOrder S; S.init(T, NZ, D, nb, bid); pg8::EpiStoreBf16 E{(bf16*)(ws + WS_Z), NZ};
+          pg8::gemm_phase<pg8::EpiStoreBf16, pg8::StaticOrder, true, true>(lds, g, S, E, tid); }
 #endif
         GSYNC();
         for (int rep = 0; rep < REP_MIXA; ++rep) { PH_BEGIN();
@@ -904,12 +926,13 @@
                 combine_chain((const float*)(ws + WS_PQ) + (size_t)ch * NC * 2 * 4096, (float*)(ws + WS_S0) + (size_t)ch * NC * 4096, kp->out + O_WKV_P + (size_t)((l * 4 + s) * NH + h) * 4096, lds, tid, wave, lane); }
         }
         GSYNC();
-        { PH_BEGIN();
+        _Pragma("unroll 1") for (int ry = 0; ry < REP_YP; ++ry) { PH_BEGIN();
             const float* S0 = (const float*)(ws + WS_S0);
-            for (int u = wave * nb + bid; u < 2048 + 256; u += NWAVES * nb) {
-                if (u < 2048) { const int task = u >> 1, hf = u & 1, ch = task / NC, c = task % NC, s = ch >> 4, h = ch & 15;
+            constexpr int UPC = CL / 64, NPU = 64 * NC * UPC;
+            for (int u = wave * nb + bid; u < NPU + 256; u += NWAVES * nb) {
+                if (u < NPU) { const int task = u / UPC, hf = u % UPC, ch = task / NC, c = task % NC, s = ch >> 4, h = ch & 15;
                     ypost_task<4>(kp, l, c == 0 ? nullptr : S0 + (size_t)(ch * NC + c) * 4096, s * 2048 + c * CL + hf * 64, h, lane); }
-                else { const int ch = u - 2048, b = ch >> 4, h = ch & 15; ypost_task<4>(kp, l, nullptr, TP + b * 64, h, lane); }
+                else { const int ch = u - NPU, b = ch >> 4, h = ch & 15; ypost_task<4>(kp, l, nullptr, TP + b * 64, h, lane); }
             }
         }
         }
@@ -921,16 +944,16 @@
 #endif
         GSYNC();
 #ifndef NO_NORM
-        { PH_BEGIN(); float* X = (float*)(ws + WS_X); norm_rows(X, X + (size_t)TP * D, kp->in[26] + l * D, nullptr, (bf16*)(ws + WS_XN), nullptr, (const float*)(ws + WS_PART), gw, ngw, lane); }
+        _Pragma("unroll 1") for (int rn = 0; rn < REP_N2; ++rn) { PH_BEGIN(); float* X = (float*)(ws + WS_X); norm_rows(X, X + (size_t)TP * D, kp->in[26] + l * D, nullptr, (bf16*)(ws + WS_XN), nullptr, rn == 0 ? (const float*)(ws + WS_PART) : nullptr, gw, ngw, lane); }
 #endif
         GSYNC();
 #ifndef NO_GEMM3
-        { PH_BEGIN(); pg8::Gemm g{(const bf16*)(ws + WS_XN), (const bf16*)(ws + WS_WGU), T, NGU, D}; pg8::StaticOrder S; S.init(T, NGU, D, nb, bid); pg8::EpiSwiGLU E{(bf16*)(ws + WS_ACT), FF};
+        _Pragma("unroll 1") for (int rg = 0; rg < REP_G3; ++rg) { PH_BEGIN(); pg8::Gemm g{(const bf16*)(ws + WS_XN), (const bf16*)(ws + WS_WGU), T, NGU, D}; pg8::StaticOrder S; S.init(T, NGU, D, nb, bid); pg8::EpiSwiGLU E{(bf16*)(ws + WS_ACT), FF};
           pg8::gemm_phase<pg8::EpiSwiGLU, pg8::StaticOrder, true, true>(lds, g, S, E, tid); }
 #endif
         GSYNC();
 #ifndef NO_GEMM4
-        { PH_BEGIN(); pg8::Gemm g{(const bf16*)(ws + WS_ACT), (const bf16*)(ws + WS_WDN), T, D, FF}; pg8::TailOrder S; S.init(D, FF, nb, bid); pg8::EpiResAdd E{(float*)(ws + WS_X), D, (float*)(ws + WS_PART)};
+        _Pragma("unroll 1") for (int rt = 0; rt < REP_T4; ++rt) { PH_BEGIN(); pg8::Gemm g{(const bf16*)(ws + WS_ACT), (const bf16*)(ws + WS_WDN), T, D, FF}; pg8::TailOrder S; S.init(D, FF, nb, bid, rt); pg8::EpiResAdd E{(float*)(ws + WS_X), D, (float*)(ws + WS_PART)};
           pg8::gemm_phase<pg8::EpiResAdd, pg8::TailOrder, true, true>(lds, g, S, E, tid); }
 #endif
         GSYNC();
```

After: 5.944 ms. -3.9%, faster.
